# Optimization experiments

Hardware: AMD Instinct MI355X
Metric: run time of the kernel (lower is better)

Reference implementation:

```python
"""One inference step (DEPTH layers) of a Hymba-style hybrid decoder with adaLN conditioning.

Each layer: x += gate(c) * W_out[ NSA(h) * silu(z_a) ++ ShortConv(h) * silu(z_c) ],
h = RMSNorm(x) * (1 + scale(c)) + shift(c), where ONE combined input projection W_in
produces every head group's inputs (NSA q, three K/V pairs and branch gates; conv h, B, C;
the two SiLU gate paths). A final RMSNorm follows the stack.
NSA = compressed-block + gathered top-k selected-block + sliding-window attention (GQA),
combined by sigmoid gates, with a shared T5 relative-position bias (32 buckets per head).
ShortConv = B * causal_depthwise_conv3(C * h).

Inputs: x_prompt (BATCH, SEQ, D_MODEL), x_sample (DEC_BATCH, DEC_SEQ, D_MODEL),
  cache_{k,v}_{cmp,slc} (DEPTH, N_POOL, PAGE_SIZE, N_KV, HEAD_DIM)   paged, past K/V
  cache_{k,v}_win (DEPTH, DEC_BATCH, min(WINDOW, PAST_LEN), N_KV, HEAD_DIM)  window buffer
  state_conv (DEPTH, DEC_BATCH, CONV_W-1, D_CONV)   last conv-input rows
  page_table (DEC_BATCH, PAST_LEN // PAGE_SIZE) int32, c_prompt (BATCH, D_MODEL),
  c_sample (DEC_BATCH, D_MODEL), then weights.
Output tuple:
  y_prompt (BATCH, SEQ, D_MODEL), y_sample (DEC_BATCH, DEC_SEQ, D_MODEL),
  prompt: k_cmp, v_cmp, k_slc, v_slc (DEPTH, BATCH, SEQ, N_KV, HEAD_DIM),
          k_win, v_win (DEPTH, BATCH, min(WINDOW, SEQ), N_KV, HEAD_DIM),
          conv (DEPTH, BATCH, CONV_W-1, D_CONV),
  sample: k_cmp, v_cmp, k_slc, v_slc (DEPTH, DEC_BATCH, DEC_SEQ, N_KV, HEAD_DIM) new rows,
          k_win, v_win (DEPTH, DEC_BATCH, min(WINDOW, PAST_LEN), N_KV, HEAD_DIM) updated buffers,
          conv (DEPTH, DEC_BATCH, CONV_W-1, D_CONV) updated buffer.
"""
import math
import jax, jax.numpy as jnp
from jax import lax
import numpy as np

D_MODEL = 1024
BATCH = 4
SEQ = 8192
DEPTH = 1
DEC_BATCH = 32
DEC_SEQ = 4
PAST_LEN = 16384
PAGE_SIZE = 128

EXPAND = 2
D_MIX = EXPAND * D_MODEL
D_ATTN = D_MIX // 2
D_CONV = D_MIX - D_ATTN
HEAD_DIM = 64
N_HEADS = D_ATTN // HEAD_DIM
N_KV = 2
HPG = N_HEADS // N_KV
D_KV = N_KV * HEAD_DIM
BLK = 64
N_SEL = 16
WINDOW = 512
CMP_HID = 2 * HEAD_DIM
CONV_W = 3
N_BUCKETS = 32
MAX_DIST = 128
Q_BLOCK = 128
EPS = 1e-6
NEG = -1e30
PROJ_SIZES = (D_ATTN, D_KV, D_KV, D_KV, D_KV, D_KV, D_KV, 3 * N_HEADS, D_CONV, D_CONV, D_CONV, D_MIX)
D_IN = sum(PROJ_SIZES)


def rmsnorm(x, g):
    xf = x.astype(jnp.float32)
    y = xf * lax.rsqrt(jnp.mean(xf * xf, axis=-1, keepdims=True) + EPS)
    return (y * g.astype(jnp.float32)).astype(x.dtype)


def t5_bucket(dist):
    n = jnp.maximum(dist, 0)
    max_exact = N_BUCKETS // 2
    nf = jnp.maximum(n, max_exact).astype(jnp.float32)
    large = max_exact + (jnp.log(nf / max_exact) / math.log(MAX_DIST / max_exact)
                         * (N_BUCKETS - max_exact)).astype(jnp.int32)
    return jnp.where(n < max_exact, n, jnp.minimum(large, N_BUCKETS - 1))


def masked_softmax(logits, mask):
    p = jax.nn.softmax(jnp.where(mask, logits.astype(jnp.float32), NEG), axis=-1)
    return p * jnp.any(mask, axis=-1, keepdims=True)


def split_proj(u):
    offs = np.cumsum((0,) + PROJ_SIZES)
    return [u[..., int(offs[i]):int(offs[i + 1])] for i in range(len(PROJ_SIZES))]


def modulate_project(x, c, ada_w, ada_b, norm_g, w_in):
    shift, scale, gate = jnp.split(c @ ada_w + ada_b, 3, axis=-1)
    h = rmsnorm(x, norm_g) * (1 + scale[:, None, :]) + shift[:, None, :]
    return split_proj(h @ w_in), gate


def kv_heads(t):
    return t.reshape(t.shape[0], t.shape[1], N_KV, HEAD_DIM)


def compress(kv, pe, w1, w2):
    b, l, g, d = kv.shape
    blocks = kv.reshape(b, l // BLK, BLK, g, d) + pe[None, None, :, None, :]
    flat = blocks.transpose(0, 1, 3, 2, 4).reshape(b, l // BLK, g, BLK * d)
    return jax.nn.silu(flat @ w1) @ w2


def to_blocks(k):
    b, l, g, d = k.shape
    return k.reshape(b, l // BLK, BLK, g, d).transpose(0, 3, 1, 2, 4)


def nsa_attend(q, gts, q_pos, k_cmp, v_cmp, k_sel, v_sel, k_win, v_win, win_pos, rel_bias):
    qs = q * (HEAD_DIM ** -0.5)
    nb = k_cmp.shape[1]
    blk_start = jnp.arange(nb, dtype=jnp.int32) * BLK
    blk_end = blk_start + BLK - 1
    tab = rel_bias.reshape(N_BUCKETS, N_KV, HPG)
    d_cmp = q_pos[:, None] - blk_end[None, :]
    m_cmp = d_cmp >= 0
    lg = jnp.einsum('bqghd,bngd->bghqn', qs, k_cmp) + tab[t5_bucket(d_cmp)].transpose(2, 3, 0, 1)
    p_cmp = masked_softmax(lg, m_cmp)
    o_cmp = jnp.einsum('bghqn,bngd->bqghd', p_cmp.astype(v_cmp.dtype), v_cmp)
    imp = p_cmp.sum(axis=2)
    score = jnp.where(m_cmp, imp, jnp.where(blk_start[None, :] <= q_pos[:, None], 2.0, -1.0))
    top_s, idx = lax.top_k(score, min(N_SEL, nb))
    gather = jax.vmap(jax.vmap(lambda kb, ix: kb[ix]))
    ks = gather(k_sel, idx)
    vs = gather(v_sel, idx)
    s_pos = idx[..., None] * BLK + jnp.arange(BLK, dtype=jnp.int32)
    d_sel = q_pos[None, None, :, None, None] - s_pos
    m_sel = (d_sel >= 0) & (top_s[..., None] >= 0)
    b_sel = jax.vmap(lambda tb, bk: tb[bk], in_axes=(1, 1), out_axes=1)(tab, t5_bucket(d_sel))
    lg = jnp.einsum('bqghd,bgqnkd->bghqnk', qs, ks) + b_sel.transpose(0, 1, 5, 2, 3, 4)
    shp = lg.shape
    p_sel = masked_softmax(lg.reshape(shp[:4] + (-1,)), m_sel.reshape(m_sel.shape[:3] + (-1,))[:, :, None])
    o_sel = jnp.einsum('bghqnk,bgqnkd->bqghd', p_sel.reshape(shp).astype(vs.dtype), vs)
    d_win = q_pos[:, None] - win_pos[None, :]
    m_win = (d_win >= 0) & (d_win <= WINDOW) & (win_pos[None, :] >= 0)
    lg = jnp.einsum('bqghd,bwgd->bghqw', qs, k_win) + tab[t5_bucket(d_win)].transpose(2, 3, 0, 1)
    p_win = masked_softmax(lg, m_win)
    o_win = jnp.einsum('bghqw,bwgd->bqghd', p_win.astype(v_win.dtype), v_win)
    g = jax.nn.sigmoid(gts.astype(jnp.float32)).astype(q.dtype)[..., None]
    return g[:, :, 0] * o_cmp + g[:, :, 1] * o_sel + g[:, :, 2] * o_win


def nsa_prompt(q, gts, kc, vc, ksl, vsl, kw, vw, cmpw, rel_bias):
    b, s = q.shape[:2]
    k_cmp, v_cmp = compress(kc, *cmpw[:3]), compress(vc, *cmpw[3:])
    k_sel, v_sel = to_blocks(ksl), to_blocks(vsl)
    pad = ((0, 0), (WINDOW, 0), (0, 0), (0, 0))
    kw_pad, vw_pad = jnp.pad(kw, pad), jnp.pad(vw, pad)

    def q_block(i):
        s0 = i * Q_BLOCK
        qb = lax.dynamic_slice_in_dim(q, s0, Q_BLOCK, axis=1)
        gb = lax.dynamic_slice_in_dim(gts, s0, Q_BLOCK, axis=1)
        kwb = lax.dynamic_slice_in_dim(kw_pad, s0, WINDOW + Q_BLOCK, axis=1)
        vwb = lax.dynamic_slice_in_dim(vw_pad, s0, WINDOW + Q_BLOCK, axis=1)
        q_pos = s0 + jnp.arange(Q_BLOCK, dtype=jnp.int32)
        w_pos = s0 - WINDOW + jnp.arange(WINDOW + Q_BLOCK, dtype=jnp.int32)
        return nsa_attend(qb, gb, q_pos, k_cmp, v_cmp, k_sel, v_sel, kwb, vwb, w_pos, rel_bias)

    o = lax.map(q_block, jnp.arange(s // Q_BLOCK, dtype=jnp.int32))
    return jnp.moveaxis(o, 0, 1).reshape(b, s, D_ATTN)


def nsa_sample(q, gts, kc, vc, ksl, vsl, kw, vw, past_kc, past_vc, past_ks, past_vs,
               buf_kw, buf_vw, cmpw, rel_bias):
    b, t = q.shape[:2]
    past = past_kc.shape[1]
    pad_len = (-(past + t)) % BLK

    def full(p, n):
        return jnp.pad(jnp.concatenate([p, n], axis=1), ((0, 0), (0, pad_len), (0, 0), (0, 0)))

    k_cmp, v_cmp = compress(full(past_kc, kc), *cmpw[:3]), compress(full(past_vc, vc), *cmpw[3:])
    k_sel, v_sel = to_blocks(full(past_ks, ksl)), to_blocks(full(past_vs, vsl))
    k_win = jnp.concatenate([buf_kw, kw], axis=1)
    v_win = jnp.concatenate([buf_vw, vw], axis=1)
    q_pos = past + jnp.arange(t, dtype=jnp.int32)
    w_pos = past - buf_kw.shape[1] + jnp.arange(buf_kw.shape[1] + t, dtype=jnp.int32)
    o = nsa_attend(q, gts, q_pos, k_cmp, v_cmp, k_sel, v_sel, k_win, v_win, w_pos, rel_bias)
    return o.reshape(b, t, D_ATTN)


def short_conv(u_pad, w):
    t = u_pad.shape[1] - (CONV_W - 1)
    return sum(w[k] * u_pad[:, k:k + t] for k in range(CONV_W))


def merge_output(x, gate, o_attn, y_conv, z, w_out):
    z_a, z_c = z[..., :D_ATTN], z[..., D_ATTN:]
    o = jnp.concatenate([o_attn * jax.nn.silu(z_a), y_conv * jax.nn.silu(z_c)], axis=-1) @ w_out
    return x + gate[:, None, :] * o


def gather_pages(cache, page_table):
    g = cache[page_table]
    return g.reshape(g.shape[0], g.shape[1] * g.shape[2], g.shape[3], g.shape[4])


def setup_inputs(seed: int = 0) -> dict:
    key = jax.random.key(seed)
    ks = jax.random.split(key, 32)
    n_pages = PAST_LEN // PAGE_SIZE
    n_used = DEC_BATCH * n_pages
    n_pool = n_used + n_used // 4
    win_buf = min(WINDOW, PAST_LEN)

    def nrm(k, shape, s=1.0):
        return s * jax.random.normal(k, shape, jnp.float32)

    page_table = jax.random.permutation(ks[0], n_pool)[:n_used].reshape(DEC_BATCH, n_pages).astype(jnp.int32)
    kv_page = (DEPTH, n_pool, PAGE_SIZE, N_KV, HEAD_DIM)
    kv_win = (DEPTH, DEC_BATCH, win_buf, N_KV, HEAD_DIM)
    return {
        "x_prompt": nrm(ks[1], (BATCH, SEQ, D_MODEL)),
        "x_sample": nrm(ks[2], (DEC_BATCH, DEC_SEQ, D_MODEL)),
        "cache_k_cmp": nrm(ks[3], kv_page),
        "cache_v_cmp": nrm(ks[4], kv_page),
        "cache_k_slc": nrm(ks[5], kv_page),
        "cache_v_slc": nrm(ks[6], kv_page),
        "cache_k_win": nrm(ks[7], kv_win),
        "cache_v_win": nrm(ks[8], kv_win),
        "state_conv": nrm(ks[9], (DEPTH, DEC_BATCH, CONV_W - 1, D_CONV)),
        "page_table": page_table,
        "c_prompt": nrm(ks[10], (BATCH, D_MODEL)),
        "c_sample": nrm(ks[11], (DEC_BATCH, D_MODEL)),
        "ada_w": nrm(ks[12], (DEPTH, D_MODEL, 3 * D_MODEL), 0.5 * D_MODEL ** -0.5),
        "ada_b": nrm(ks[13], (DEPTH, 3 * D_MODEL), 0.02),
        "norm_g": 1.0 + nrm(ks[14], (DEPTH, D_MODEL), 0.02),
        "w_in": nrm(ks[15], (DEPTH, D_MODEL, D_IN), D_MODEL ** -0.5),
        "cmp_pe_k": nrm(ks[16], (DEPTH, BLK, HEAD_DIM), 0.1),
        "cmp_w1_k": nrm(ks[17], (DEPTH, BLK * HEAD_DIM, CMP_HID), (BLK * HEAD_DIM) ** -0.5),
        "cmp_w2_k": nrm(ks[18], (DEPTH, CMP_HID, HEAD_DIM), CMP_HID ** -0.5),
        "cmp_pe_v": nrm(ks[19], (DEPTH, BLK, HEAD_DIM), 0.1),
        "cmp_w1_v": nrm(ks[20], (DEPTH, BLK * HEAD_DIM, CMP_HID), (BLK * HEAD_DIM) ** -0.5),
        "cmp_w2_v": nrm(ks[21], (DEPTH, CMP_HID, HEAD_DIM), CMP_HID ** -0.5),
        "conv_w": nrm(ks[22], (DEPTH, CONV_W, D_CONV), 0.5),
        "w_out": nrm(ks[23], (DEPTH, D_MIX, D_MODEL), D_MIX ** -0.5),
        "rel_bias": nrm(ks[24], (N_BUCKETS, N_HEADS), 0.5),
        "final_g": 1.0 + nrm(ks[25], (D_MODEL,), 0.02),
    }


def reference(x_prompt, x_sample, cache_k_cmp, cache_v_cmp, cache_k_slc, cache_v_slc,
              cache_k_win, cache_v_win, state_conv, page_table, c_prompt, c_sample,
              ada_w, ada_b, norm_g, w_in, cmp_pe_k, cmp_w1_k, cmp_w2_k, cmp_pe_v, cmp_w1_v,
              cmp_w2_v, conv_w, w_out, rel_bias, final_g):
    xp, xs = x_prompt, x_sample
    prompt_states, sample_states = [], []
    for l in range(DEPTH):
        cmpw = (cmp_pe_k[l], cmp_w1_k[l], cmp_w2_k[l], cmp_pe_v[l], cmp_w1_v[l], cmp_w2_v[l])
        (q, kc, vc, ksl, vsl, kw, vw, gts, hc, bc, cc, z), gate = modulate_project(
            xp, c_prompt, ada_w[l], ada_b[l], norm_g[l], w_in[l])
        b, s = q.shape[:2]
        q = q.reshape(b, s, N_KV, HPG, HEAD_DIM)
        gts = gts.reshape(b, s, 3, N_KV, HPG)
        kc, vc, ksl, vsl, kw, vw = (kv_heads(t) for t in (kc, vc, ksl, vsl, kw, vw))
        o_attn = nsa_prompt(q, gts, kc, vc, ksl, vsl, kw, vw, cmpw, rel_bias)
        u = cc * hc
        y_conv = bc * short_conv(jnp.pad(u, ((0, 0), (CONV_W - 1, 0), (0, 0))), conv_w[l])
        xp = merge_output(xp, gate, o_attn, y_conv, z, w_out[l])
        w_keep = min(WINDOW, s)
        prompt_states.append((kc, vc, ksl, vsl, kw[:, -w_keep:], vw[:, -w_keep:], u[:, -(CONV_W - 1):]))
        (q, kc, vc, ksl, vsl, kw, vw, gts, hc, bc, cc, z), gate = modulate_project(
            xs, c_sample, ada_w[l], ada_b[l], norm_g[l], w_in[l])
        b, t = q.shape[:2]
        q = q.reshape(b, t, N_KV, HPG, HEAD_DIM)
        gts = gts.reshape(b, t, 3, N_KV, HPG)
        kc, vc, ksl, vsl, kw, vw = (kv_heads(a) for a in (kc, vc, ksl, vsl, kw, vw))
        buf_kw, buf_vw = cache_k_win[l], cache_v_win[l]
        o_attn = nsa_sample(q, gts, kc, vc, ksl, vsl, kw, vw,
                            gather_pages(cache_k_cmp[l], page_table), gather_pages(cache_v_cmp[l], page_table),
                            gather_pages(cache_k_slc[l], page_table), gather_pages(cache_v_slc[l], page_table),
                            buf_kw, buf_vw, cmpw, rel_bias)
        u = cc * hc
        u_pad = jnp.concatenate([state_conv[l].astype(u.dtype), u], axis=1)
        y_conv = bc * short_conv(u_pad, conv_w[l])
        xs = merge_output(xs, gate, o_attn, y_conv, z, w_out[l])
        nbuf = buf_kw.shape[1]
        new_kw = jnp.concatenate([buf_kw, kw], axis=1)[:, -nbuf:]
        new_vw = jnp.concatenate([buf_vw, vw], axis=1)[:, -nbuf:]
        sample_states.append((kc, vc, ksl, vsl, new_kw, new_vw, u_pad[:, -(CONV_W - 1):]))
    y_prompt = rmsnorm(xp, final_g)
    y_sample = rmsnorm(xs, final_g)
    p_kc, p_vc, p_ks, p_vs, p_kw, p_vw, p_cv = (jnp.stack(a) for a in zip(*prompt_states))
    s_kc, s_vc, s_ks, s_vs, s_kw, s_vw, s_cv = (jnp.stack(a) for a in zip(*sample_states))
    return (y_prompt, y_sample, p_kc, p_vc, p_ks, p_vs, p_kw, p_vw, p_cv,
            s_kc, s_vc, s_ks, s_vs, s_kw, s_vw, s_cv)
```

## Files before the change

kernel.hip:

```cpp
#include <hip/hip_runtime.h>
#include <cstdio>
#include <cstdint>

#define LAS __attribute__((address_space(3)))
#define GAS __attribute__((address_space(1)))
typedef unsigned short bf16_t;
typedef short bf16x8 __attribute__((ext_vector_type(8)));
typedef float f32x4 __attribute__((ext_vector_type(4)));
typedef unsigned u32x4 __attribute__((ext_vector_type(4)));
typedef unsigned u32x2 __attribute__((ext_vector_type(2)));

constexpr int DM = 1024, SEQ = 8192, NB = 4, DB = 32, DS = 4, PAST = 16384;
constexpr int NPR = NB * SEQ;
constexpr int NSR = DB * DS;
constexpr int MROWS = 33024;
constexpr int DIN = 6960, NIN_PAD = 7168, DMIX = 2048;
constexpr int C_Q = 0, C_KV = 1024, C_G = 1792, C_HC = 1840, C_BC = 2864, C_CC = 3888, C_ZA = 4912, C_ZC = 5936;
constexpr float LOG2E = 1.4426950408889634f;
constexpr float QSCALE = 0.125f * LOG2E;
constexpr float EPS = 1e-6f;
constexpr float NEG_INF = -__builtin_inff();

constexpr size_t O_YP = 0;
constexpr size_t O_YS = O_YP + (size_t)NPR * DM;
constexpr size_t O_PKC = O_YS + (size_t)NSR * DM;
constexpr size_t SZ_PKV = (size_t)NPR * 128;
constexpr size_t O_PKW = O_PKC + 4 * SZ_PKV;
constexpr size_t SZ_PW = (size_t)NB * 512 * 128;
constexpr size_t O_PCV = O_PKW + 2 * SZ_PW;
constexpr size_t O_SKC = O_PCV + (size_t)NB * 2 * 1024;
constexpr size_t SZ_SKV = (size_t)NSR * 128;
constexpr size_t O_SKW = O_SKC + 4 * SZ_SKV;
constexpr size_t SZ_SW = (size_t)DB * 512 * 128;
constexpr size_t O_SCV = O_SKW + 2 * SZ_SW;
constexpr size_t O_END = O_SCV + (size_t)DB * 2 * 1024;
static_assert(O_END == 55320576, "output size");

constexpr size_t MiB = 1u << 20;
constexpr size_t WS_CTL = 0, CTL_ZERO_BYTES = 1 * MiB;
constexpr size_t WS_MOD = 1 * MiB;
constexpr size_t WS_BT = 1 * MiB + 512 * 1024;
constexpr size_t WS_B1 = WS_BT + 16384;
constexpr size_t WS_WINT = 2 * MiB;
constexpr size_t WS_WOUTT = 18 * MiB;
constexpr size_t WS_W1T = 22 * MiB;
constexpr size_t WS_KCMPP = 24 * MiB;
constexpr size_t WS_VCMPT = 24 * MiB + 512 * 1024;
constexpr size_t WS_KCMPS = 25 * MiB;
constexpr size_t WS_VCMPS = 29 * MiB;
constexpr size_t WS_G = 33 * MiB;
constexpr size_t WS_RSQ = 40 * MiB;
constexpr size_t WS_H = 48 * MiB;
constexpr size_t WS_Q = 114 * MiB;
constexpr size_t WS_SZA = 179 * MiB;
constexpr size_t WS_U = 244 * MiB;
constexpr size_t WS_BCZ = 309 * MiB;
constexpr size_t WS_OWIN = 374 * MiB;
constexpr size_t WS_A2 = 439 * MiB;
constexpr size_t WS_KC = 568 * MiB;
constexpr size_t WS_VC = 576 * MiB, WS_KSL = 584 * MiB, WS_KW = 592 * MiB, WS_VSLT = 600 * MiB, WS_VWT = 608 * MiB;
constexpr size_t WS_END = 616 * MiB;

constexpr int LDS_CTL = 153600;
constexpr int LDS_BYTES = 153600 + 1024;

__device__ __forceinline__ unsigned pk_bf16(float lo, float hi) { unsigned r; asm("v_cvt_pk_bf16_f32 %0, %1, %2" : "=v"(r) : "v"(lo), "v"(hi)); return r; }
__device__ __forceinline__ float bf2f(unsigned short b) { return __uint_as_float(((unsigned)b) << 16); }
__device__ __forceinline__ float bflo(unsigned w) { return __uint_as_float(w << 16); }
__device__ __forceinline__ float bfhi(unsigned w) { return __uint_as_float(w & 0xffff0000u); }
__device__ __forceinline__ float fexp2(float x) { return __builtin_amdgcn_exp2f(x); }
__device__ __forceinline__ float frcp(float x) { return __builtin_amdgcn_rcpf(x); }
__device__ __forceinline__ float sigmoidf_(float x) { return frcp(1.f + fexp2(-LOG2E * x)); }
__device__ __forceinline__ float siluf_(float x) { return x * sigmoidf_(x); }
__device__ __forceinline__ float wave_sum(float v) {
#pragma unroll
    for (int o = 1; o < 64; o <<= 1) v += __shfl_xor(v, o);
    return v;
}
__device__ __forceinline__ float wave_max(float v) {
#pragma unroll
    for (int o = 1; o < 64; o <<= 1) v = fmaxf(v, __shfl_xor(v, o));
    return v;
}

__device__ __forceinline__ float xmax_16_32(float m) {
    auto a = __builtin_amdgcn_permlane16_swap(__float_as_uint(m), __float_as_uint(m), false, false); m = fmaxf(__uint_as_float(a[0]), __uint_as_float(a[1]));
    auto b = __builtin_amdgcn_permlane32_swap(__float_as_uint(m), __float_as_uint(m), false, false); return fmaxf(__uint_as_float(b[0]), __uint_as_float(b[1]));
}
__device__ __forceinline__ float xsum_16_32(float m) {
    auto a = __builtin_amdgcn_permlane16_swap(__float_as_uint(m), __float_as_uint(m), false, false); m = __uint_as_float(a[0]) + __uint_as_float(a[1]);
    auto b = __builtin_amdgcn_permlane32_swap(__float_as_uint(m), __float_as_uint(m), false, false); return __uint_as_float(b[0]) + __uint_as_float(b[1]);
}
__device__ __forceinline__ float dpp_sum8(float v) {
    v += __uint_as_float(__builtin_amdgcn_update_dpp(0, __float_as_uint(v), 0xB1, 0xf, 0xf, false));
    v += __uint_as_float(__builtin_amdgcn_update_dpp(0, __float_as_uint(v), 0x4E, 0xf, 0xf, false));
    v += __uint_as_float(__builtin_amdgcn_update_dpp(0, __float_as_uint(v), 0x141, 0xf, 0xf, false));
    return v;
}
#define LDS_WAIT() asm volatile("s_waitcnt lgkmcnt(0)" ::: "memory")
#define VM_WAIT() asm volatile("s_waitcnt vmcnt(0)" ::: "memory")

#define XB_TMO      128
#define XB_XCNT(j)  (256  + 64 * (j))
#define XB_XSUB(j)  (1280 + 64 * (j))
#define XB_XGEN(j)  (2304 + 64 * (j))
#define XB_TOP      3328
#define XB_TOPGEN   3392
#define XCD_BAR_WORDS 3456
#define XB_SPIN_CAP (1u << 18)
__device__ __forceinline__ unsigned xb_ld(unsigned* p)              { return __hip_atomic_load(p, __ATOMIC_RELAXED, __HIP_MEMORY_SCOPE_AGENT); }
__device__ __forceinline__ unsigned xb_add(unsigned* p, unsigned v) { return __hip_atomic_fetch_add(p, v, __ATOMIC_RELAXED, __HIP_MEMORY_SCOPE_AGENT); }
__device__ __forceinline__ unsigned xb_xcc_id() { return (unsigned)__builtin_amdgcn_s_getreg((3 << 11) | 20) & 0xFu; }
#define XB_SPIN(cond, bar) do { unsigned _sp = 0; while (cond) { __builtin_amdgcn_s_sleep(1); \
    if ((++_sp & 255u) == 0u) { if (xb_ld(&(bar)[XB_TMO])) break; if (_sp > XB_SPIN_CAP) { atomicAdd(&(bar)[XB_TMO], 1u); break; } } } } while (0)
struct XcdBarrier { unsigned* bar; unsigned x; volatile LAS unsigned* st; };
__device__ __forceinline__ XcdBarrier xcd_barrier_post(unsigned* bar, volatile LAS unsigned* st) {
    XcdBarrier b; b.bar = bar; b.x = xb_xcc_id(); b.st = st;
    if (threadIdx.x == 0) (void)xb_add(&bar[XB_XCNT(b.x)], 1u);
    return b;
}
__device__ __forceinline__ void xcd_barrier_complete(unsigned* bar, unsigned x, unsigned& nloc, unsigned& nx) {
    const unsigned G = gridDim.x * gridDim.y * gridDim.z;
    unsigned sum, cnt, mine, sp = 0u;
    for (;;) {
        sum = 0u; cnt = 0u; mine = 0u;
#pragma unroll
        for (unsigned j = 0; j < 16; ++j) { const unsigned c = xb_ld(&bar[XB_XCNT(j)]); sum += c; cnt += (c > 0u) ? 1u : 0u; mine = (j == x) ? c : mine; }
        if (sum == G) break;
        __builtin_amdgcn_s_sleep(1);
        if ((++sp & 255u) == 0u) { if (xb_ld(&bar[XB_TMO])) break; if (sp > XB_SPIN_CAP) { atomicAdd(&bar[XB_TMO], 1u); break; } }
    }
    nloc = mine > 0u ? mine : 1u; nx = cnt > 0u ? cnt : 1u;
}
__device__ __forceinline__ void xcd_barrier(const XcdBarrier& b) {
    asm volatile("s_waitcnt vmcnt(0)" ::: "memory");
    __syncthreads();
    if (threadIdx.x == 0) {
        unsigned* bar = b.bar;
        __builtin_amdgcn_s_waitcnt(0);
        unsigned nloc = b.st[0], nx = b.st[1];
        if (nloc == 0u) { xcd_barrier_complete(bar, b.x, nloc, nx); b.st[0] = nloc; b.st[1] = nx; }
        const unsigned old = xb_add(&bar[XB_XSUB(b.x)], 1u);
        const unsigned gen = old / nloc;
        if (old + 1u == (gen + 1u) * nloc) {
            __builtin_amdgcn_fence(__ATOMIC_RELEASE, "agent");
            asm volatile("s_waitcnt vmcnt(0)" ::: "memory");
            const unsigned og = xb_add(&bar[XB_TOP], 1u);
            const unsigned tg = og / nx;
            if (og + 1u == (tg + 1u) * nx) xb_add(&bar[XB_TOPGEN], 1u);
            else XB_SPIN(xb_ld(&bar[XB_TOPGEN]) == tg, bar);
            __builtin_amdgcn_fence(__ATOMIC_ACQUIRE, "agent");
            xb_add(&bar[XB_XGEN(b.x)], 1u);
            asm volatile("s_waitcnt vmcnt(0)" ::: "memory");
        } else {
            XB_SPIN(xb_ld(&bar[XB_XGEN(b.x)]) == gen, bar);
            __builtin_amdgcn_fence(__ATOMIC_ACQUIRE, "agent");
            asm volatile("s_waitcnt vmcnt(0)" ::: "memory");
        }
    }
    __syncthreads();
}

namespace pg8 {
constexpr int BM = 256, BK = 64, HALF = 128, HTB = HALF * BK * 2, STAGE_BYTES = 8 * HTB, NXCD = 8, WGM = 8;
__host__ __device__ __forceinline__ int lds_byte(int r, int c) { const int st = (r >> 4) * 2 + (c >> 5), rr = r & 15, cc = c & 31, ob = rr * 64 + cc * 2; return st * 1024 + (ob ^ (((ob >> 9) & 1) << 5)); }
__host__ __device__ __forceinline__ void stage_rc(int b, int& R, int& C) { const int st = b / 1024, sb = b % 1024, swz = sb ^ (((sb >> 9) & 1) << 5); R = (st >> 1) * 16 + swz / 64; C = (st & 1) * 32 + (swz % 64) / 2; }
struct Unit { int pm, pn; };
struct Gemm { const bf16_t* A; const bf16_t* Bt; int M, N, K; };
struct StaticOrder {
    int nM, nN, nwg, G, c;
    __host__ __device__ void init(int M, int N, int G_, int c_) { nM = M / BM; nN = N / BM; nwg = nM * nN; G = G_; c = c_; }
    __host__ __device__ bool next(int i, Unit& u) const {
        const long L = (long)i * G + c; if (L >= nwg) return false;
        int wgid = (int)L; { const int q = nwg / NXCD, r = nwg % NXCD, xcd = wgid % NXCD, off = wgid / NXCD; wgid = (xcd < r ? xcd * (q + 1) : r * (q + 1) + (xcd - r) * q) + off; }
        const int nig = WGM * nN, gid = wgid / nig, fm = gid * WGM, gsz = (nM - fm) < WGM ? (nM - fm) : WGM;
        u.pm = fm + ((wgid % nig) % gsz); u.pn = (wgid % nig) / gsz; return true;
    }
    __device__ __forceinline__ void a_ready(const Unit&) const {}
    __device__ __forceinline__ void done(const Unit&) const {}
};
template <class Epi, class Sched, bool ALIGN_EPI = false, bool SP2 = false>
__device__ __forceinline__ void gemm_phase(LAS unsigned char* lds, const Gemm g, const Sched& S, const Epi& E) {
    const int tid = threadIdx.x, wid = __builtin_amdgcn_readfirstlane(tid >> 6), lane = tid & 63, wr = wid >> 2, wc = wid & 3, fr = lane & 15, fq = lane >> 4;
    const int K = g.K, nt = K / BK;
    unsigned voffA[2], voffB[2];
#pragma unroll
    for (int i = 0; i < 2; ++i) { int R, C; stage_rc(tid * 16 + i * 8192, R, C); voffA[i] = (unsigned)(R * K + C) * 2u; voffB[i] = (unsigned)(R * K + C) * 2u; }
    const size_t kstep = (size_t)(BK * 2);
    const size_t hstep = (size_t)HALF * K * 2;
    const size_t tstep = 2 * hstep;
    const unsigned ldsw = (unsigned)wid * 1024u;
    const int aoff = lds_byte(wr * 64 + fr, fq * 8), boff = lds_byte(wc * 32 + fr, fq * 8);
#define PG8_SA(b, h) (((b) * 2 + (h)) * HTB)
#define PG8_SB(b, h) ((4 + (b) * 2 + (h)) * HTB)
#define PG8_STAGE(bufoff, gbase, voff) do { _Pragma("unroll") for (int _i = 0; _i < 2; ++_i) \
        __builtin_amdgcn_global_load_lds((const unsigned*)((const char*)(gbase) + (voff)[_i]), (LAS unsigned*)(lds + (bufoff) + ldsw + _i * 8192), 16, 0, 0); } while (0)
#define PG8_LDA(dst, b, h) do { _Pragma("unroll") for (int m = 0; m < 4; ++m) _Pragma("unroll") for (int k = 0; k < 2; ++k) dst[m][k] = *(const LAS bf16x8*)(lds + PG8_SA(b, h) + aoff + m * 2048 + k * 1024); } while (0)
#define PG8_LDB(dst, b, h) do { _Pragma("unroll") for (int n = 0; n < 2; ++n) _Pragma("unroll") for (int k = 0; k < 2; ++k) dst[n][k] = *(const LAS bf16x8*)(lds + PG8_SB(b, h) + boff + n * 2048 + k * 1024); } while (0)
#define PG8_MMA(ai, bj, At, Bt) do { __builtin_amdgcn_s_setprio(1); _Pragma("unroll") for (int m = 0; m < 4; ++m) _Pragma("unroll") for (int n = 0; n < 2; ++n) _Pragma("unroll") for (int k = 0; k < 2; ++k) \
        acc[ai][bj][m][n] = __builtin_amdgcn_mfma_f32_16x16x32_bf16(Bt[n][k], At[m][k], acc[ai][bj][m][n], 0, 0, 0); __builtin_amdgcn_s_setprio(0); } while (0)
#define PG8_WAIT_V(n) asm volatile("s_waitcnt vmcnt(" #n ")" ::: "memory")
#define PG8_WAIT_L(n) asm volatile("s_waitcnt lgkmcnt(" #n ")" ::: "memory")
#define PG8_BAR __builtin_amdgcn_s_barrier()
#define PG8_SCHED __builtin_amdgcn_sched_barrier(0)
    Unit cur, nxt; int ui = 0;
    if (!S.next(0, cur)) return;
    f32x4 acc[2][2][4][2];
#pragma unroll
    for (int a = 0; a < 2; ++a)
#pragma unroll
        for (int b = 0; b < 2; ++b)
#pragma unroll
            for (int m = 0; m < 4; ++m)
#pragma unroll
                for (int n = 0; n < 2; ++n) acc[a][b][m][n] = (f32x4){0.f, 0.f, 0.f, 0.f};
    bf16x8 At[4][2], B0[2][2], B1[2][2];
    const char* cA = (const char*)g.A + (size_t)cur.pm * tstep; const char* cB = (const char*)g.Bt + (size_t)cur.pn * tstep;
    S.a_ready(cur);
    if constexpr (SP2) {
        PG8_STAGE(PG8_SB(0, 0), cB, voffB); PG8_STAGE(PG8_SB(0, 1), cB + hstep, voffB); PG8_STAGE(PG8_SA(0, 0), cA, voffA); PG8_STAGE(PG8_SA(0, 1), cA + hstep, voffA);
        if (wr == 1) PG8_BAR;
        PG8_WAIT_V(2); PG8_BAR;
        PG8_STAGE(PG8_SB(1, 0), cB + kstep, voffB); PG8_STAGE(PG8_SA(1, 0), cA + kstep, voffA); PG8_STAGE(PG8_SB(1, 1), cB + hstep + kstep, voffB);
        PG8_WAIT_V(6); PG8_BAR;
    } else {
        PG8_STAGE(PG8_SB(0, 0), cB, voffB); PG8_STAGE(PG8_SA(0, 0), cA, voffA); PG8_STAGE(PG8_SB(0, 1), cB + hstep, voffB); PG8_STAGE(PG8_SA(0, 1), cA + hstep, voffA);
        if (wr == 1) PG8_BAR;
        PG8_WAIT_V(4); PG8_BAR;
        PG8_STAGE(PG8_SB(1, 0), cB + kstep, voffB); PG8_STAGE(PG8_SA(1, 0), cA + kstep, voffA); PG8_STAGE(PG8_SB(1, 1), cB + hstep + kstep, voffB);
        PG8_WAIT_V(6); PG8_BAR;
    }
    for (;;) {
        const bool has_next = S.next(ui + 1, nxt);
        const char* nA = has_next ? (const char*)g.A + (size_t)nxt.pm * tstep : cA; const char* nB = has_next ? (const char*)g.Bt + (size_t)nxt.pn * tstep : cB;
        for (int t = 0; t < nt; t += 2) {
            const bool last = (t == nt - 2);
            const char* a1 = cA + (size_t)(t + 1) * kstep;
            const char* a2 = last ? nA : cA + (size_t)(t + 2) * kstep; const char* b2 = last ? nB : cB + (size_t)(t + 2) * kstep;
            const char* a3 = a2 + kstep; const char* b3 = b2 + kstep;
            if (last && has_next) S.a_ready(nxt);
            if constexpr (SP2) {
            PG8_LDB(B0, 0, 0); PG8_LDB(B1, 0, 1); PG8_SCHED; PG8_LDA(At, 0, 0); PG8_STAGE(PG8_SA(1, 1), a1 + hstep, voffA);
            PG8_WAIT_V(8); PG8_WAIT_L(0); PG8_BAR; PG8_MMA(0, 0, At, B0); PG8_MMA(0, 1, At, B1); PG8_BAR; PG8_SCHED;
            PG8_LDA(At, 0, 1); PG8_STAGE(PG8_SB(0, 0), b2, voffB); PG8_STAGE(PG8_SB(0, 1), b2 + hstep, voffB); PG8_STAGE(PG8_SA(0, 0), a2, voffA);
            PG8_WAIT_V(8); PG8_WAIT_L(0); PG8_BAR; PG8_MMA(1, 0, At, B0); PG8_MMA(1, 1, At, B1); PG8_BAR; PG8_SCHED;
            PG8_LDB(B0, 1, 0); PG8_LDB(B1, 1, 1); PG8_SCHED; PG8_LDA(At, 1, 0); PG8_STAGE(PG8_SA(0, 1), a2 + hstep, voffA);
            PG8_WAIT_V(8); PG8_WAIT_L(0); PG8_BAR; PG8_MMA(0, 0, At, B0); PG8_MMA(0, 1, At, B1); PG8_BAR; PG8_SCHED;
            PG8_LDA(At, 1, 1); PG8_STAGE(PG8_SB(1, 0), b3, voffB); PG8_STAGE(PG8_SB(1, 1), b3 + hstep, voffB); PG8_STAGE(PG8_SA(1, 0), a3, voffA);
            PG8_WAIT_V(8); PG8_WAIT_L(0); PG8_BAR; PG8_MMA(1, 0, At, B0); PG8_MMA(1, 1, At, B1); PG8_BAR; PG8_SCHED;
            } else {
            PG8_LDB(B0, 0, 0); PG8_SCHED; PG8_LDA(At, 0, 0); PG8_STAGE(PG8_SA(1, 1), a1 + hstep, voffA);
            PG8_WAIT_L(8); PG8_BAR; PG8_WAIT_L(0); PG8_MMA(0, 0, At, B0); PG8_BAR; PG8_SCHED;
            PG8_LDB(B1, 0, 1); PG8_STAGE(PG8_SB(0, 0), b2, voffB);
            PG8_BAR; PG8_WAIT_L(0); PG8_MMA(0, 1, At, B1); PG8_BAR;
            PG8_LDA(At, 0, 1); PG8_STAGE(PG8_SA(0, 0), a2, voffA);
            PG8_BAR; PG8_WAIT_L(0); PG8_MMA(1, 0, At, B0); PG8_BAR; PG8_SCHED;
            PG8_STAGE(PG8_SB(0, 1), b2 + hstep, voffB);
            PG8_WAIT_V(6); PG8_BAR; PG8_MMA(1, 1, At, B1); PG8_BAR;
            PG8_LDB(B0, 1, 0); PG8_SCHED; PG8_LDA(At, 1, 0); PG8_STAGE(PG8_SA(0, 1), a2 + hstep, voffA);
            PG8_WAIT_L(8); PG8_BAR; PG8_WAIT_L(0); PG8_MMA(0, 0, At, B0); PG8_BAR; PG8_SCHED;
            PG8_LDB(B1, 1, 1); PG8_STAGE(PG8_SB(1, 0), b3, voffB);
            PG8_BAR; PG8_WAIT_L(0); PG8_MMA(0, 1, At, B1); PG8_BAR;
            PG8_LDA(At, 1, 1); PG8_STAGE(PG8_SA(1, 0), a3, voffA);
            PG8_BAR; PG8_WAIT_L(0); PG8_MMA(1, 0, At, B0); PG8_BAR; PG8_SCHED;
            PG8_STAGE(PG8_SB(1, 1), b3 + hstep, voffB);
            PG8_WAIT_V(6); PG8_BAR; PG8_MMA(1, 1, At, B1); PG8_BAR;
            }
        }
        if constexpr (ALIGN_EPI) { if (wr == 0) PG8_BAR; }
        E(acc, cur, wr, wc, fr, fq); S.done(cur);
        if (!has_next) break;
#pragma unroll
        for (int a = 0; a < 2; ++a)
#pragma unroll
            for (int b = 0; b < 2; ++b)
#pragma unroll
                for (int m = 0; m < 4; ++m)
#pragma unroll
                    for (int n = 0; n < 2; ++n) acc[a][b][m][n] = (f32x4){0.f, 0.f, 0.f, 0.f};
        cur = nxt; cA = nA; cB = nB; ++ui;
        if constexpr (ALIGN_EPI) { if (wr == 1) PG8_BAR; }
    }
    PG8_WAIT_V(0);
    if constexpr (!ALIGN_EPI) { if (wr == 0) PG8_BAR; }
    PG8_BAR;
#undef PG8_SA
#undef PG8_SB
#undef PG8_STAGE
#undef PG8_LDA
#undef PG8_LDB
#undef PG8_MMA
#undef PG8_WAIT_V
#undef PG8_WAIT_L
#undef PG8_BAR
#undef PG8_SCHED
}
}

struct Args {
    const float* x_prompt; const float* x_sample;
    const float* cache_k_cmp; const float* cache_v_cmp; const float* cache_k_slc; const float* cache_v_slc;
    const float* cache_k_win; const float* cache_v_win; const float* state_conv; const int* page_table;
    const float* c_prompt; const float* c_sample; const float* ada_w; const float* ada_b; const float* norm_g; const float* w_in;
    const float* cmp_pe_k; const float* cmp_w1_k; const float* cmp_w2_k; const float* cmp_pe_v; const float* cmp_w1_v; const float* cmp_w2_v;
    const float* conv_w; const float* w_out; const float* rel_bias; const float* final_g;
    float* out; unsigned char* ws; int ph_lo, ph_hi;
};
struct Frame {
    LAS unsigned char* lds; int tid, lane, wave, G, bid;
};

__host__ __device__ __forceinline__ int vslot32(int kk) { return kk < 16 ? 8 * (kk >> 2) + (kk & 3) : 8 * ((kk - 16) >> 2) + 4 + (kk & 3); }
__host__ __device__ __forceinline__ int inv_perm32(int lo) { return 16 * ((lo >> 2) & 1) + 4 * (lo >> 3) + (lo & 3); }

__device__ __forceinline__ void transpose_item(const float* W, int ldw, int src0, int nvalid, bf16_t* WT, int K, int dst0, bool perm, int k0, LAS float* scr, int lane) {
    const int c = lane & 31;
#pragma unroll 8
    for (int i = 0; i < 32; ++i) { const int kk = 2 * i + (lane >> 5); scr[kk * 33 + c] = (c < nvalid) ? W[(size_t)(k0 + kk) * ldw + src0 + c] : 0.f; }
    LDS_WAIT(); asm volatile("" ::: "memory");
    const int c8 = lane & 7;
#pragma unroll
    for (int j = 0; j < 4; ++j) { const int n = (lane >> 3) + 8 * j; const LAS float* s = scr + (8 * c8) * 33 + n;
        u32x4 o; o.x = pk_bf16(s[0 * 33], s[1 * 33]); o.y = pk_bf16(s[2 * 33], s[3 * 33]); o.z = pk_bf16(s[4 * 33], s[5 * 33]); o.w = pk_bf16(s[6 * 33], s[7 * 33]);
        const int dn = perm ? inv_perm32(n) : n;
        *(u32x4*)(WT + (size_t)(dst0 + dn) * K + k0 + 8 * c8) = o; }
    LDS_WAIT(); asm volatile("" ::: "memory");
}
__device__ __forceinline__ void win_group_src(int pg, int& src0, int& nvalid) {
    const int pn = pg >> 3, bj = (pg >> 2) & 1, wc = pg & 3; nvalid = 32;
    if (pn < 4) src0 = C_Q + 256 * pn + 128 * bj + 32 * wc;
    else if (pn < 8) src0 = C_ZA + 256 * (pn - 4) + 128 * bj + 32 * wc;
    else if (pn < 11) src0 = C_KV + 128 * (2 * (pn - 8) + bj) + 32 * wc;
    else if (pn == 11) { src0 = C_G + 32 * wc; nvalid = bj ? 0 : (wc == 0 ? 32 : (wc == 1 ? 16 : 0)); if (nvalid == 0) src0 = 0; }
    else if (pn < 20) src0 = (bj ? C_CC : C_HC) + 128 * (pn - 12) + 32 * wc;
    else src0 = (bj ? C_ZC : C_BC) + 128 * (pn - 20) + 32 * wc;
}

__device__ __forceinline__ void p0a(const Args& a, Frame& F) {
    unsigned char* ws = a.ws;
    {
        LAS float* scr = (LAS float*)(F.lds + F.wave * 8704);
        const int gw = F.bid * 8 + F.wave, NGW = F.G * 8;
        constexpr int I_IN = 224 * 16, I_OUT = 32 * 32, I_W1 = 4 * 64;
        constexpr int NITEMS = I_IN + I_OUT + 2 * I_W1;
        for (int it = gw; it < NITEMS; it += NGW) {
            int r = it;
            if (r < I_IN) { const int pg = r >> 4, kb = r & 15; int src0, nv; win_group_src(pg, src0, nv);
                transpose_item(a.w_in, DIN, src0, nv, (bf16_t*)(ws + WS_WINT), DM, pg * 32, true, kb * 64, scr, F.lane); continue; }
            r -= I_IN;
            if (r < I_OUT) { const int pg = r >> 5, kb = r & 31;
                transpose_item(a.w_out, DM, pg * 32, 32, (bf16_t*)(ws + WS_WOUTT), DMIX, pg * 32, true, kb * 64, scr, F.lane); continue; }
            r -= I_OUT;
            const int kv = r >= I_W1; if (kv) r -= I_W1;
            { const int pg = r >> 6, kb = r & 63;
              transpose_item(kv ? a.cmp_w1_v : a.cmp_w1_k, 128, pg * 32, 32, (bf16_t*)(ws + WS_W1T) + (size_t)kv * 128 * 4096, 4096, pg * 32, false, kb * 64, scr, F.lane); }
        }
    }
    __syncthreads();
    {
        LAS float* CS = (LAS float*)(F.lds) + F.wave * (18 * 128);
        LAS float* RED = (LAS float*)(F.lds + 73728);
        float* MOD = (float*)(ws + WS_MOD);
        for (int job = F.bid; job < 96; job += F.G) {
            const int cg = job >> 1, rh = job & 1, n = cg * 64 + F.lane, kb = F.wave * 128;
            for (int i = F.lane; i < 18 * 128; i += 64) { const int r = rh * 18 + i / 128, k = kb + (i & 127);
                CS[i] = (r < 4) ? a.c_prompt[r * DM + k] : a.c_sample[(r - 4) * DM + k]; }
            LDS_WAIT(); asm volatile("" ::: "memory");
            float acc[18];
#pragma unroll
            for (int r = 0; r < 18; ++r) acc[r] = 0.f;
            for (int k16 = 0; k16 < 128; k16 += 16) {
                float wv[16];
#pragma unroll
                for (int i = 0; i < 16; ++i) wv[i] = a.ada_w[(size_t)(kb + k16 + i) * 3072 + n];
#pragma unroll
                for (int q = 0; q < 4; ++q)
#pragma unroll
                    for (int r = 0; r < 18; ++r) { const f32x4 c4 = *(const LAS f32x4*)(CS + r * 128 + k16 + 4 * q); acc[r] += c4.x * wv[4 * q] + c4.y * wv[4 * q + 1] + c4.z * wv[4 * q + 2] + c4.w * wv[4 * q + 3]; }
            }
#pragma unroll
            for (int r = 0; r < 18; ++r) RED[(F.wave * 18 + r) * 64 + F.lane] = acc[r];
            __syncthreads();
            for (int o = F.tid; o < 18 * 64; o += 512) { const int r = o >> 6, l = o & 63; float s = 0.f;
#pragma unroll
                for (int w = 0; w < 8; ++w) s += RED[(w * 18 + r) * 64 + l];
                MOD[(rh * 18 + r) * 3072 + cg * 64 + l] = s + a.ada_b[cg * 64 + l]; }
            __syncthreads();
        }
    }
    if (F.bid == F.G - 3) {
        float* BT = (float*)(ws + WS_BT);
        for (int i = F.tid; i < 129 * 16; i += 512) { const int d = i >> 4, hh = i & 15; int bk;
            if (d < 16) bk = d; else { int lg = 16 + (int)(log((double)d / 16.0) / log(8.0) * 16.0); bk = lg < 31 ? lg : 31; }
            BT[i] = a.rel_bias[bk * 16 + hh] * LOG2E; }
    }
    {
        const size_t per = (size_t)508 * 128 / 4;
        const size_t total = 2 * DB * per;
        for (size_t i = (size_t)F.bid * 512 + F.tid; i < total; i += (size_t)F.G * 512) {
            const int t = (int)(i / (DB * per)); const size_t r = i % (DB * per); const int sb = (int)(r / per); const size_t o = r % per;
            const f32x4* src = (const f32x4*)((t ? a.cache_v_win : a.cache_k_win) + ((size_t)sb * 512 + 4) * 128) + o;
            f32x4* dst = (f32x4*)(a.out + O_SKW + (size_t)t * SZ_SW + (size_t)sb * 512 * 128) + o;
            *dst = *src;
        }
    }
}

__device__ __forceinline__ void p0b_rows(const Args& a, Frame& F) {
    const float* MOD = (const float*)(a.ws + WS_MOD); bf16_t* H = (bf16_t*)(a.ws + WS_H);
    const int gw = F.bid * 8 + F.wave, NGW = F.G * 8;
    for (int row = gw; row < MROWS; row += NGW) {
        unsigned long long* o8 = (unsigned long long*)(H + (size_t)row * DM) + F.lane;
        if (row >= NPR + NSR) {
#pragma unroll
            for (int j = 0; j < 4; ++j) o8[64 * j] = 0ull;
            continue; }
        const float* xr; int mr;
        if (row < NPR) { xr = a.x_prompt + (size_t)row * DM; mr = row >> 13; } else { xr = a.x_sample + (size_t)(row - NPR) * DM; mr = 4 + ((row - NPR) >> 2); }
        const f32x4* x4 = (const f32x4*)xr + F.lane;
        f32x4 v[4]; float s = 0.f;
#pragma unroll
        for (int j = 0; j < 4; ++j) { v[j] = x4[64 * j]; s += (v[j].x * v[j].x + v[j].y * v[j].y) + (v[j].z * v[j].z + v[j].w * v[j].w); }
        const float rstd = 1.f / sqrtf(wave_sum(s) * (1.f / DM) + EPS);
        const float* shift = MOD + (size_t)mr * 3072; const float* scale = shift + 1024;
#pragma unroll
        for (int j = 0; j < 4; ++j) { const int c = 4 * F.lane + 256 * j;
            const f32x4 g = *(const f32x4*)(a.norm_g + c), sc = *(const f32x4*)(scale + c), sh = *(const f32x4*)(shift + c);
            const f32x4 y = (v[j] * rstd * g) * (sc + 1.f) + sh;
            o8[64 * j] = (unsigned long long)pk_bf16(y.x, y.y) | ((unsigned long long)pk_bf16(y.z, y.w) << 32); }
    }
}

struct EpiIn {
    float* out; unsigned char* ws;
    __device__ __forceinline__ void operator()(const f32x4 (&acc)[2][2][4][2], const pg8::Unit& u, int wr, int wc, int fr, int fq) const {
        const int pn = u.pn, lc0 = wc * 32 + fq * 8;
#pragma unroll
        for (int ai = 0; ai < 2; ++ai)
#pragma unroll
            for (int m = 0; m < 4; ++m) {
                const int row = u.pm * 256 + ai * 128 + wr * 64 + m * 16 + fr;
                if (row >= NPR + NSR) continue;
                const f32x4 a0 = acc[ai][0][m][0], a1 = acc[ai][0][m][1], b0 = acc[ai][1][m][0], b1 = acc[ai][1][m][1];
                if (pn < 4) {
                    bf16_t* d = (bf16_t*)(ws + WS_Q) + (size_t)row * DM + 256 * pn + lc0;
                    u32x4 w0, w1;
                    w0.x = pk_bf16(a0.x * QSCALE, a0.y * QSCALE); w0.y = pk_bf16(a0.z * QSCALE, a0.w * QSCALE); w0.z = pk_bf16(a1.x * QSCALE, a1.y * QSCALE); w0.w = pk_bf16(a1.z * QSCALE, a1.w * QSCALE);
                    w1.x = pk_bf16(b0.x * QSCALE, b0.y * QSCALE); w1.y = pk_bf16(b0.z * QSCALE, b0.w * QSCALE); w1.z = pk_bf16(b1.x * QSCALE, b1.y * QSCALE); w1.w = pk_bf16(b1.z * QSCALE, b1.w * QSCALE);
                    *(u32x4*)d = w0; *(u32x4*)(d + 128) = w1;
                } else if (pn < 8) {
                    bf16_t* d = (bf16_t*)(ws + WS_SZA) + (size_t)row * DM + 256 * (pn - 4) + lc0;
                    u32x4 w0, w1;
                    w0.x = pk_bf16(siluf_(a0.x), siluf_(a0.y)); w0.y = pk_bf16(siluf_(a0.z), siluf_(a0.w)); w0.z = pk_bf16(siluf_(a1.x), siluf_(a1.y)); w0.w = pk_bf16(siluf_(a1.z), siluf_(a1.w));
                    w1.x = pk_bf16(siluf_(b0.x), siluf_(b0.y)); w1.y = pk_bf16(siluf_(b0.z), siluf_(b0.w)); w1.z = pk_bf16(siluf_(b1.x), siluf_(b1.y)); w1.w = pk_bf16(siluf_(b1.z), siluf_(b1.w));
                    *(u32x4*)d = w0; *(u32x4*)(d + 128) = w1;
                } else if (pn < 11) {
#pragma unroll
                    for (int bj = 0; bj < 2; ++bj) {
                        const int ti = 2 * (pn - 8) + bj; const f32x4 v0 = bj ? b0 : a0, v1 = bj ? b1 : a1;
                        float* fo = nullptr;
                        if (row < NPR) {
                            const int s = row & (SEQ - 1), b = row >> 13;
                            if (ti < 4) fo = out + O_PKC + (size_t)ti * SZ_PKV + (size_t)row * 128 + lc0;
                            else if (s >= SEQ - 512) fo = out + O_PKW + (size_t)(ti - 4) * SZ_PW + ((size_t)b * 512 + (s - (SEQ - 512))) * 128 + lc0;
                            if (ti == 0 || ti == 1 || ti == 2 || ti == 4) {
                                const size_t base = ti == 0 ? WS_KC : ti == 1 ? WS_VC : ti == 2 ? WS_KSL : WS_KW;
                                u32x4 w; w.x = pk_bf16(v0.x, v0.y); w.y = pk_bf16(v0.z, v0.w); w.z = pk_bf16(v1.x, v1.y); w.w = pk_bf16(v1.z, v1.w);
                                *(u32x4*)((bf16_t*)(ws + base) + (size_t)row * 128 + lc0) = w;
                            } else {
                                bf16_t* vt = (bf16_t*)(ws + (ti == 3 ? WS_VSLT : WS_VWT));
                                const int g = lc0 >> 6, d0 = lc0 & 63, blk = s >> 6, kk = s & 63, slot = (kk & 32) + vslot32(kk & 31);
                                bf16_t* p = vt + (((size_t)(b * 2 + g) * 128 + blk) * 64 + d0) * 64 + slot;
                                const unsigned w0 = pk_bf16(v0.x, v0.y), w1 = pk_bf16(v0.z, v0.w), w2 = pk_bf16(v1.x, v1.y), w3 = pk_bf16(v1.z, v1.w);
                                p[0] = (bf16_t)w0; p[64] = (bf16_t)(w0 >> 16); p[128] = (bf16_t)w1; p[192] = (bf16_t)(w1 >> 16);
                                p[256] = (bf16_t)w2; p[320] = (bf16_t)(w2 >> 16); p[384] = (bf16_t)w3; p[448] = (bf16_t)(w3 >> 16);
                            }
                        } else {
                            const int sr = row - NPR, sb = sr >> 2, t = sr & 3;
                            if (ti < 4) fo = out + O_SKC + (size_t)ti * SZ_SKV + (size_t)sr * 128 + lc0;
                            else fo = out + O_SKW + (size_t)(ti - 4) * SZ_SW + ((size_t)sb * 512 + 508 + t) * 128 + lc0;
                        }
                        if (fo) { *(f32x4*)fo = v0; *(f32x4*)(fo + 4) = v1; }
                    }
                } else if (pn == 11) {
                    if (lc0 < 48) { float* d = (float*)(ws + WS_G) + (size_t)row * 48 + lc0;
                        *(f32x4*)d = (f32x4){sigmoidf_(a0.x), sigmoidf_(a0.y), sigmoidf_(a0.z), sigmoidf_(a0.w)};
                        *(f32x4*)(d + 4) = (f32x4){sigmoidf_(a1.x), sigmoidf_(a1.y), sigmoidf_(a1.z), sigmoidf_(a1.w)}; }
                } else if (pn < 20) {
                    const int ch = 128 * (pn - 12) + lc0; const f32x4 u0 = a0 * b0, u1 = a1 * b1;
                    u32x4 w; w.x = pk_bf16(u0.x, u0.y); w.y = pk_bf16(u0.z, u0.w); w.z = pk_bf16(u1.x, u1.y); w.w = pk_bf16(u1.z, u1.w);
                    *(u32x4*)((bf16_t*)(ws + WS_U) + (size_t)row * DM + ch) = w;
                    float* fo = nullptr;
                    if (row < NPR) { const int s = row & (SEQ - 1); if (s >= SEQ - 2) fo = out + O_PCV + ((size_t)(row >> 13) * 2 + (s - (SEQ - 2))) * 1024 + ch; }
                    else { const int sr = row - NPR, t = sr & 3; if (t >= 2) fo = out + O_SCV + ((size_t)(sr >> 2) * 2 + (t - 2)) * 1024 + ch; }
                    if (fo) { *(f32x4*)fo = u0; *(f32x4*)(fo + 4) = u1; }
                } else {
                    const int ch = 128 * (pn - 20) + lc0;
                    u32x4 w; w.x = pk_bf16(a0.x * siluf_(b0.x), a0.y * siluf_(b0.y)); w.y = pk_bf16(a0.z * siluf_(b0.z), a0.w * siluf_(b0.w));
                    w.z = pk_bf16(a1.x * siluf_(b1.x), a1.y * siluf_(b1.y)); w.w = pk_bf16(a1.z * siluf_(b1.z), a1.w * siluf_(b1.w));
                    *(u32x4*)((bf16_t*)(ws + WS_BCZ) + (size_t)row * DM + ch) = w;
                }
            }
    }
};

struct EpiOut {
    float* out; unsigned char* ws; const float* x_prompt; const float* x_sample;
    __device__ __forceinline__ void operator()(const f32x4 (&acc)[2][2][4][2], const pg8::Unit& u, int wr, int wc, int fr, int fq) const {
        const int pn = u.pn, lc0 = wc * 32 + fq * 8; const float* MOD = (const float*)(ws + WS_MOD); float* RSQ = (float*)(ws + WS_RSQ);
#pragma unroll
        for (int ai = 0; ai < 2; ++ai)
#pragma unroll
            for (int m = 0; m < 4; ++m) {
                const int row = u.pm * 256 + ai * 128 + wr * 64 + m * 16 + fr;
                const bool valid = row < NPR + NSR; float ss = 0.f;
                if (valid) {
                    const float* xr; float* yr; int mr;
                    if (row < NPR) { xr = x_prompt + (size_t)row * DM; yr = out + O_YP + (size_t)row * DM; mr = row >> 13; }
                    else { xr = x_sample + (size_t)(row - NPR) * DM; yr = out + O_YS + (size_t)(row - NPR) * DM; mr = 4 + ((row - NPR) >> 2); }
                    const float* gate = MOD + (size_t)mr * 3072 + 2048;
#pragma unroll
                    for (int bj = 0; bj < 2; ++bj)
#pragma unroll
                        for (int n = 0; n < 2; ++n) { const int c = 256 * pn + 128 * bj + lc0 + 4 * n;
                            const f32x4 o = *(const f32x4*)(xr + c) + *(const f32x4*)(gate + c) * acc[ai][bj][m][n];
                            ss += (o.x * o.x + o.y * o.y) + (o.z * o.z + o.w * o.w);
                            *(f32x4*)(yr + c) = o; }
                }
                ss += __shfl_xor(ss, 16); ss += __shfl_xor(ss, 32);
                if (valid && fq == 0) RSQ[(size_t)row * 16 + pn * 4 + wc] = ss;
            }
    }
};

__device__ __forceinline__ void p5_rows(const Args& a, Frame& F) {
    const float* RSQ = (const float*)(a.ws + WS_RSQ);
    const int gw = F.bid * 8 + F.wave, NGW = F.G * 8;
    for (int row = gw; row < NPR + NSR; row += NGW) {
        float s = (F.lane < 16) ? RSQ[(size_t)row * 16 + F.lane] : 0.f;
        s = wave_sum(s);
        const float rstd = 1.f / sqrtf(s * (1.f / DM) + EPS);
        f32x4* y4 = (f32x4*)(row < NPR ? a.out + O_YP + (size_t)row * DM : a.out + O_YS + (size_t)(row - NPR) * DM) + F.lane;
#pragma unroll
        for (int j = 0; j < 4; ++j) { const f32x4 g = *((const f32x4*)a.final_g + F.lane + 64 * j); y4[64 * j] = y4[64 * j] * rstd * g; }
    }
}

__device__ __forceinline__ void conv_rows(const Args& a, Frame& F) {
    const bf16_t* U = (const bf16_t*)(a.ws + WS_U); const bf16_t* BCZ = (const bf16_t*)(a.ws + WS_BCZ); bf16_t* A2 = (bf16_t*)(a.ws + WS_A2);
    const size_t total = (size_t)(NPR + NSR) * 128;
    for (size_t i = (size_t)F.bid * 512 + F.tid; i < total; i += (size_t)F.G * 512) {
        const int row = (int)(i >> 7), c = (int)(i & 127) * 8;
        float um2[8], um1[8], u0[8], bz[8];
        { const u32x4 w = *(const u32x4*)(U + (size_t)row * DM + c); u0[0] = bflo(w.x); u0[1] = bfhi(w.x); u0[2] = bflo(w.y); u0[3] = bfhi(w.y); u0[4] = bflo(w.z); u0[5] = bfhi(w.z); u0[6] = bflo(w.w); u0[7] = bfhi(w.w); }
        { const u32x4 w = *(const u32x4*)(BCZ + (size_t)row * DM + c); bz[0] = bflo(w.x); bz[1] = bfhi(w.x); bz[2] = bflo(w.y); bz[3] = bfhi(w.y); bz[4] = bflo(w.z); bz[5] = bfhi(w.z); bz[6] = bflo(w.w); bz[7] = bfhi(w.w); }
        int t; const float* st = nullptr;
        if (row < NPR) t = row & (SEQ - 1); else { t = (row - NPR) & 3; st = a.state_conv + (size_t)((row - NPR) >> 2) * 2 * 1024 + c; }
        if (t >= 1) { const u32x4 w = *(const u32x4*)(U + (size_t)(row - 1) * DM + c); um1[0] = bflo(w.x); um1[1] = bfhi(w.x); um1[2] = bflo(w.y); um1[3] = bfhi(w.y); um1[4] = bflo(w.z); um1[5] = bfhi(w.z); um1[6] = bflo(w.w); um1[7] = bfhi(w.w); }
        else if (st) {
#pragma unroll
            for (int j = 0; j < 8; ++j) um1[j] = st[1024 + j]; }
        else {
#pragma unroll
            for (int j = 0; j < 8; ++j) um1[j] = 0.f; }
        if (t >= 2) { const u32x4 w = *(const u32x4*)(U + (size_t)(row - 2) * DM + c); um2[0] = bflo(w.x); um2[1] = bfhi(w.x); um2[2] = bflo(w.y); um2[3] = bfhi(w.y); um2[4] = bflo(w.z); um2[5] = bfhi(w.z); um2[6] = bflo(w.w); um2[7] = bfhi(w.w); }
        else if (st) {
#pragma unroll
            for (int j = 0; j < 8; ++j) um2[j] = st[(t == 1 ? 1024 : 0) + j]; }
        else {
#pragma unroll
            for (int j = 0; j < 8; ++j) um2[j] = 0.f; }
        float r[8];
#pragma unroll
        for (int j = 0; j < 8; ++j) r[j] = (a.conv_w[c + j] * um2[j] + a.conv_w[1024 + c + j] * um1[j] + a.conv_w[2048 + c + j] * u0[j]) * bz[j];
        u32x4 o; o.x = pk_bf16(r[0], r[1]); o.y = pk_bf16(r[2], r[3]); o.z = pk_bf16(r[4], r[5]); o.w = pk_bf16(r[6], r[7]);
        *(u32x4*)(A2 + (size_t)row * DMIX + 1024 + c) = o;
    }
}
__device__ __forceinline__ void a2_zero_pad(const Args& a, Frame& F) {
    bf16_t* A2 = (bf16_t*)(a.ws + WS_A2) + (size_t)(NPR + NSR) * DMIX;
    const size_t total = (size_t)(MROWS - NPR - NSR) * DMIX / 8;
    for (size_t i = (size_t)F.bid * 512 + F.tid; i < total; i += (size_t)F.G * 512) *(u32x4*)(A2 + i * 8) = (u32x4){0u, 0u, 0u, 0u};
}

template <int MODE> __device__ __forceinline__ void compress_unit(const Args& a, Frame& F, int kv, int tl) {
    LAS unsigned char* L = F.lds;
    constexpr int PITCH = 72, STG = 128 * PITCH * 2;
    const int tid = F.tid, lane = F.lane, w = F.wave, r16 = lane & 15, kq = lane >> 4;
    const int R = tid >> 2, c4 = tid & 3;
    const float* srcf = nullptr; const bf16_t* srcb = nullptr;
    if (MODE == 0) { const int sb = tl >> 2, blk = (tl & 3) * 64 + (R >> 1), g = R & 1; const int page = a.page_table[sb * 128 + (blk >> 1)];
        srcf = (kv ? a.cache_v_cmp : a.cache_k_cmp) + (((size_t)page * 128 + (blk & 1) * 64) * 2 + g) * 64 + c4 * 16; }
    else { const int GR = tl * 128 + R, bblk = GR >> 1, g = GR & 1, b = bblk >> 7, blk = bblk & 127;
        srcb = (const bf16_t*)(a.ws + (kv ? WS_VC : WS_KC)) + ((size_t)(b * SEQ + blk * 64)) * 128 + g * 64 + c4 * 16; }
    const bf16_t* wsrc = (const bf16_t*)(a.ws + WS_W1T) + (size_t)kv * 128 * 4096 + (size_t)R * 4096 + c4 * 16;
    const int wm = w >> 1, wn = w & 1;
    f32x4 acc[2][4];
#pragma unroll
    for (int i = 0; i < 2; ++i)
#pragma unroll
        for (int j = 0; j < 4; ++j) acc[i][j] = (f32x4){0.f, 0.f, 0.f, 0.f};
    u32x4 ra[2], rb[2];
    const float* pe = (kv ? a.cmp_pe_v : a.cmp_pe_k) + c4 * 16;
    auto load = [&](int ks) {
        const f32x4* pp = (const f32x4*)(pe + ks * 64); const f32x4 e0 = pp[0], e1 = pp[1], e2 = pp[2], e3 = pp[3];
        f32x4 v0, v1, v2, v3;
        if (MODE == 0) { const f32x4* p = (const f32x4*)(srcf + (size_t)ks * 128); v0 = p[0]; v1 = p[1]; v2 = p[2]; v3 = p[3]; }
        else { const u32x4* p = (const u32x4*)(srcb + (size_t)ks * 128); const u32x4 w0 = p[0], w1 = p[1];
            v0 = (f32x4){bflo(w0.x), bfhi(w0.x), bflo(w0.y), bfhi(w0.y)}; v1 = (f32x4){bflo(w0.z), bfhi(w0.z), bflo(w0.w), bfhi(w0.w)};
            v2 = (f32x4){bflo(w1.x), bfhi(w1.x), bflo(w1.y), bfhi(w1.y)}; v3 = (f32x4){bflo(w1.z), bfhi(w1.z), bflo(w1.w), bfhi(w1.w)}; }
        v0 = v0 + e0; v1 = v1 + e1; v2 = v2 + e2; v3 = v3 + e3;
        ra[0] = (u32x4){pk_bf16(v0.x, v0.y), pk_bf16(v0.z, v0.w), pk_bf16(v1.x, v1.y), pk_bf16(v1.z, v1.w)};
        ra[1] = (u32x4){pk_bf16(v2.x, v2.y), pk_bf16(v2.z, v2.w), pk_bf16(v3.x, v3.y), pk_bf16(v3.z, v3.w)};
        const u32x4* q = (const u32x4*)(wsrc + ks * 64); rb[0] = q[0]; rb[1] = q[1];
    };
    auto store = [&](int st) {
        LAS unsigned char* pa = L + st * STG + (R * PITCH + c4 * 16) * 2; LAS unsigned char* pb = L + 2 * STG + st * STG + (R * PITCH + c4 * 16) * 2;
        *(LAS u32x4*)pa = ra[0]; *(LAS u32x4*)(pa + 16) = ra[1]; *(LAS u32x4*)pb = rb[0]; *(LAS u32x4*)(pb + 16) = rb[1];
    };
    load(0); store(0); __syncthreads();
    for (int ks = 0; ks < 64; ++ks) {
        const int st = ks & 1;
        if (ks + 1 < 64) load(ks + 1);
        LAS const unsigned char* As = L + st * STG; LAS const unsigned char* Bs = L + 2 * STG + st * STG;
#pragma unroll
        for (int s = 0; s < 2; ++s) {
            bf16x8 af[2], bfr[4];
#pragma unroll
            for (int mi = 0; mi < 2; ++mi) af[mi] = *(const LAS bf16x8*)(As + ((32 * wm + 16 * mi + r16) * PITCH + 32 * s + 8 * kq) * 2);
#pragma unroll
            for (int ni = 0; ni < 4; ++ni) bfr[ni] = *(const LAS bf16x8*)(Bs + ((64 * wn + 16 * ni + r16) * PITCH + 32 * s + 8 * kq) * 2);
#pragma unroll
            for (int mi = 0; mi < 2; ++mi)
#pragma unroll
                for (int ni = 0; ni < 4; ++ni) acc[mi][ni] = __builtin_amdgcn_mfma_f32_16x16x32_bf16(af[mi], bfr[ni], acc[mi][ni], 0, 0, 0);
        }
        if (ks + 1 < 64) store(st ^ 1);
        __syncthreads();
    }
    LAS float* HID = (LAS float*)L; LAS float* W2s = (LAS float*)(L + 67584);
#pragma unroll
    for (int mi = 0; mi < 2; ++mi)
#pragma unroll
        for (int ni = 0; ni < 4; ++ni) { const int col = 64 * wn + 16 * ni + r16;
#pragma unroll
            for (int r = 0; r < 4; ++r) HID[(32 * wm + 16 * mi + 4 * kq + r) * 132 + col] = siluf_(acc[mi][ni][r]); }
    { const f32x4* w2 = (const f32x4*)(kv ? a.cmp_w2_v : a.cmp_w2_k);
#pragma unroll
      for (int i = 0; i < 4; ++i) ((LAS f32x4*)W2s)[tid + 512 * i] = w2[tid + 512 * i]; }
    __syncthreads();
    {
        float o[16];
#pragma unroll
        for (int j = 0; j < 16; ++j) o[j] = 0.f;
        for (int n = 0; n < 128; ++n) { const float h = HID[R * 132 + n]; const LAS f32x4* wr = (const LAS f32x4*)(W2s + n * 64 + c4 * 16);
#pragma unroll
            for (int q = 0; q < 4; ++q) { const f32x4 wv = wr[q]; o[4 * q] += h * wv.x; o[4 * q + 1] += h * wv.y; o[4 * q + 2] += h * wv.z; o[4 * q + 3] += h * wv.w; } }
        if (MODE == 0) { const int sb = tl >> 2, blk = (tl & 3) * 64 + (R >> 1), g = R & 1;
            float* d = (float*)(a.ws + (kv ? WS_VCMPS : WS_KCMPS)) + ((size_t)(sb * 2 + g) * 256 + blk) * 64 + c4 * 16;
#pragma unroll
            for (int q = 0; q < 4; ++q) *(f32x4*)(d + 4 * q) = (f32x4){o[4 * q], o[4 * q + 1], o[4 * q + 2], o[4 * q + 3]}; }
        else { const int GR = tl * 128 + R, bblk = GR >> 1, g = GR & 1, b = bblk >> 7, blk = bblk & 127;
            if (kv == 0) { bf16_t* d = (bf16_t*)(a.ws + WS_KCMPP) + ((size_t)(b * 2 + g) * 128 + blk) * 64 + c4 * 16;
                *(u32x4*)d = (u32x4){pk_bf16(o[0], o[1]), pk_bf16(o[2], o[3]), pk_bf16(o[4], o[5]), pk_bf16(o[6], o[7])};
                *(u32x4*)(d + 8) = (u32x4){pk_bf16(o[8], o[9]), pk_bf16(o[10], o[11]), pk_bf16(o[12], o[13]), pk_bf16(o[14], o[15])}; }
            else { bf16_t* d = (bf16_t*)(a.ws + WS_VCMPT) + ((size_t)(b * 2 + g) * 64 + c4 * 16) * 128 + (blk & ~31) + vslot32(blk & 31);
#pragma unroll
                for (int j = 0; j < 16; ++j) d[(size_t)j * 128] = (bf16_t)(pk_bf16(o[j], 0.f) & 0xffffu); } }
    }
    __syncthreads();
}

__device__ __forceinline__ int swz_off(int row, int chunk) { return row * 128 + ((chunk ^ (row & 7)) << 4); }
constexpr int NST = 4, STB = 16384;
__device__ __forceinline__ void tile_dma(const bf16_t* Kbg, const bf16_t* Vtbg, int j, LAS unsigned char* stage, int w, int lane) {
    const int c = w * 64 + lane, row = c >> 3, sc = (c & 7) ^ (row & 7);
    __builtin_amdgcn_global_load_lds((const unsigned*)(Kbg + (size_t)(64 * j + row) * 128 + sc * 8), (LAS unsigned*)(stage + w * 1024), 16, 0, 0);
    __builtin_amdgcn_global_load_lds((const unsigned*)(Vtbg + (size_t)j * 4096 + row * 64 + sc * 8), (LAS unsigned*)(stage + 8192 + w * 1024), 16, 0, 0);
}
__device__ __forceinline__ void tile_wait(int ahead) {
    if (ahead >= 2) asm volatile("s_waitcnt vmcnt(4)" ::: "memory"); else if (ahead == 1) asm volatile("s_waitcnt vmcnt(2)" ::: "memory"); else asm volatile("s_waitcnt vmcnt(0)" ::: "memory");
}
__device__ __forceinline__ void build_xt(const Args& a, Frame& F, int off, int DMAX, int NE, int DLIM, int g) {
    const float* BT = (const float*)(a.ws + WS_BT); LAS float* d = (LAS float*)(F.lds + off);
    for (int i = F.tid; i < NE * 8; i += 512) { const int dd = DMAX - (i >> 3); d[i] = (dd < 0 || dd > DLIM) ? NEG_INF : BT[(dd > 128 ? 128 : dd) * 16 + g * 8 + (i & 7)]; }
}
constexpr float LAZY_THR = 20.f;
template <int DMAX, bool COLSEL>
__device__ __forceinline__ void pair_tile(f32x4 (&O)[4], float& mrun, float& lrun, const bf16x8 (&Qf)[2], LAS const unsigned char* Kt, LAS const unsigned char* Vt,
                                          LAS const float* XT, int r16, int kq, bool colsel, int dbase, int hh) {
    const int dbc = dbase < DMAX ? dbase : DMAX;
    LAS const float* bp = XT + (4 * kq - dbc + DMAX) * 8 + (hh & 7);
    bf16x8 kf[4][2], vf[4][2]; f32x4 bs[4];
#pragma unroll
    for (int m = 0; m < 4; ++m)
#pragma unroll
        for (int s = 0; s < 2; ++s) kf[m][s] = *(const LAS bf16x8*)(Kt + swz_off(16 * m + r16, 4 * s + kq));
#pragma unroll
    for (int m = 0; m < 4; ++m)
#pragma unroll
        for (int r = 0; r < 4; ++r) bs[m][r] = bp[(16 * m + r) * 8];
    asm volatile("" ::: "memory");
    f32x4 S[4];
#pragma unroll
    for (int m = 0; m < 4; ++m) { S[m] = __builtin_amdgcn_mfma_f32_16x16x32_bf16(kf[m][0], Qf[0], (f32x4){0.f, 0.f, 0.f, 0.f}, 0, 0, 0); S[m] = __builtin_amdgcn_mfma_f32_16x16x32_bf16(kf[m][1], Qf[1], S[m], 0, 0, 0); }
#pragma unroll
    for (int md = 0; md < 4; ++md)
#pragma unroll
        for (int s = 0; s < 2; ++s) vf[md][s] = *(const LAS bf16x8*)(Vt + swz_off(16 * md + r16, 4 * s + kq));
    asm volatile("" ::: "memory");
    float mx4[4];
#pragma unroll
    for (int m = 0; m < 4; ++m) { S[m] = S[m] + bs[m];
        mx4[m] = fmaxf(fmaxf(S[m][0], S[m][1]), fmaxf(S[m][2], S[m][3])); }
    float mx = fmaxf(fmaxf(mx4[0], mx4[1]), fmaxf(mx4[2], mx4[3]));
    if (COLSEL && !colsel) mx = NEG_INF;
    if (__any(mx > mrun + LAZY_THR)) {
        mx = xmax_16_32(mx);
        const float mnew = fmaxf(mrun, mx), msafe = (mnew == NEG_INF) ? 0.f : mnew;
        const float alpha = fexp2(mrun - msafe);
        lrun *= alpha; mrun = mnew;
#pragma unroll
        for (int md = 0; md < 4; ++md) O[md] = O[md] * alpha;
    }
    const float mref = (COLSEL && !colsel) ? __builtin_inff() : ((mrun == NEG_INF) ? 0.f : mrun);
    float ps4[4];
#pragma unroll
    for (int m = 0; m < 4; ++m) {
#pragma unroll
        for (int r = 0; r < 4; ++r) S[m][r] = fexp2(S[m][r] - mref);
        ps4[m] = (S[m][0] + S[m][1]) + (S[m][2] + S[m][3]); }
    lrun += (ps4[0] + ps4[1]) + (ps4[2] + ps4[3]);
    bf16x8 Pf[2];
#pragma unroll
    for (int s = 0; s < 2; ++s) { const u32x4 w = (u32x4){pk_bf16(S[2 * s][0], S[2 * s][1]), pk_bf16(S[2 * s][2], S[2 * s][3]), pk_bf16(S[2 * s + 1][0], S[2 * s + 1][1]), pk_bf16(S[2 * s + 1][2], S[2 * s + 1][3])};
        Pf[s] = __builtin_bit_cast(bf16x8, w); }
#pragma unroll
    for (int md = 0; md < 4; ++md) { O[md] = __builtin_amdgcn_mfma_f32_16x16x32_bf16(vf[md][0], Pf[0], O[md], 0, 0, 0); O[md] = __builtin_amdgcn_mfma_f32_16x16x32_bf16(vf[md][1], Pf[1], O[md], 0, 0, 0); }
}

template <int DMAX>
__device__ __forceinline__ void quad_tile(f32x4 (&O)[4][4], float (&mrun)[4], float (&lrun)[4], LAS const bf16x8* QL, LAS const unsigned char* Kt, LAS const unsigned char* Vt,
                                          LAS const float* XT, int r16, int kq, int dbase0, int hh) {
    bf16x8 Pf[4][2];
    bf16x8 kf[4][2], vf[4][2];
    LAS const float* bp3 = XT + (4 * kq - dbase0 - 6 + DMAX) * 8 + (hh & 7);
#pragma unroll
    for (int m = 0; m < 4; ++m)
#pragma unroll
        for (int s = 0; s < 2; ++s) kf[m][s] = *(const LAS bf16x8*)(Kt + swz_off(16 * m + r16, 4 * s + kq));
    f32x4 bs[2][4]; bf16x8 qn[2][2];
#pragma unroll
    for (int m = 0; m < 4; ++m)
#pragma unroll
        for (int r = 0; r < 4; ++r) bs[0][m][r] = bp3[(16 * m + r + 6) * 8];
    qn[0][0] = QL[0]; qn[0][1] = QL[64];
    asm volatile("" ::: "memory");
#pragma unroll
    for (int p = 0; p < 4; ++p) {
        if (p < 3) {
#pragma unroll
            for (int m = 0; m < 4; ++m)
#pragma unroll
                for (int r = 0; r < 4; ++r) bs[(p + 1) & 1][m][r] = bp3[(16 * m + r + 6 - 2 * (p + 1)) * 8];
            qn[(p + 1) & 1][0] = QL[((p + 1) * 2) * 64]; qn[(p + 1) & 1][1] = QL[((p + 1) * 2 + 1) * 64];
        }
        asm volatile("" ::: "memory");
        f32x4 S[4];
#pragma unroll
        for (int m = 0; m < 4; ++m) { S[m] = __builtin_amdgcn_mfma_f32_16x16x32_bf16(kf[m][0], qn[p & 1][0], (f32x4){0.f, 0.f, 0.f, 0.f}, 0, 0, 0); S[m] = __builtin_amdgcn_mfma_f32_16x16x32_bf16(kf[m][1], qn[p & 1][1], S[m], 0, 0, 0); }
        float mx4[4];
#pragma unroll
        for (int m = 0; m < 4; ++m) { S[m] = S[m] + bs[p & 1][m]; mx4[m] = fmaxf(fmaxf(S[m][0], S[m][1]), fmaxf(S[m][2], S[m][3])); }
        float mx = fmaxf(fmaxf(mx4[0], mx4[1]), fmaxf(mx4[2], mx4[3]));
        if (__any(mx > mrun[p] + LAZY_THR)) {
            mx = xmax_16_32(mx);
            const float mnew = fmaxf(mrun[p], mx), msafe = (mnew == NEG_INF) ? 0.f : mnew;
            const float alpha = fexp2(mrun[p] - msafe);
            lrun[p] *= alpha; mrun[p] = mnew;
#pragma unroll
            for (int md = 0; md < 4; ++md) O[p][md] = O[p][md] * alpha;
        }
        const float mref = (mrun[p] == NEG_INF) ? 0.f : mrun[p];
        float ps4[4];
#pragma unroll
        for (int m = 0; m < 4; ++m) {
#pragma unroll
            for (int r = 0; r < 4; ++r) S[m][r] = fexp2(S[m][r] - mref);
            ps4[m] = (S[m][0] + S[m][1]) + (S[m][2] + S[m][3]); }
        lrun[p] += (ps4[0] + ps4[1]) + (ps4[2] + ps4[3]);
#pragma unroll
        for (int s = 0; s < 2; ++s) { const u32x4 w = (u32x4){pk_bf16(S[2 * s][0], S[2 * s][1]), pk_bf16(S[2 * s][2], S[2 * s][3]), pk_bf16(S[2 * s + 1][0], S[2 * s + 1][1]), pk_bf16(S[2 * s + 1][2], S[2 * s + 1][3])};
            Pf[p][s] = __builtin_bit_cast(bf16x8, w); }
    }
#pragma unroll
    for (int md = 0; md < 4; ++md)
#pragma unroll
        for (int s = 0; s < 2; ++s) vf[md][s] = *(const LAS bf16x8*)(Vt + swz_off(16 * md + r16, 4 * s + kq));
#pragma unroll
    for (int p = 0; p < 4; ++p)
#pragma unroll
        for (int md = 0; md < 4; ++md) { O[p][md] = __builtin_amdgcn_mfma_f32_16x16x32_bf16(vf[md][0], Pf[p][0], O[p][md], 0, 0, 0); O[p][md] = __builtin_amdgcn_mfma_f32_16x16x32_bf16(vf[md][1], Pf[p][1], O[p][md], 0, 0, 0); }
}

constexpr int AT_RING = 0;
constexpr int AT_KCMP = 65536;
constexpr int AT_VCMP = 81920;
constexpr int AT_SCORE = 98304;
constexpr int AT_XT = 131072;
constexpr int WIN_XT = 65536;
constexpr int WIN_QL = 65536 + 20480;
constexpr int SEL_DMAX = 255, SEL_NE = 319, WIN_DMAX = 575, WIN_NE = 639;
static_assert(AT_XT + SEL_NE * 32 <= LDS_CTL && WIN_XT + WIN_NE * 32 <= WIN_QL && WIN_QL + 65536 <= LDS_CTL, "attention LDS map");

__device__ __forceinline__ void win_unit(const Args& a, Frame& F, int b, int g, int qb) {
    LAS unsigned char* L = F.lds; const int lane = F.lane, w = F.wave, r16 = lane & 15, kq = lane >> 4, slot = r16 >> 3, h = r16 & 7, hh = g * 8 + h;
    const bf16_t* Kbg = (const bf16_t*)(a.ws + WS_KW) + (size_t)b * SEQ * 128 + g * 64;
    const bf16_t* Vtbg = (const bf16_t*)(a.ws + WS_VWT) + (size_t)(b * 2 + g) * 128 * 4096;
    const bf16_t* Qb = (const bf16_t*)(a.ws + WS_Q);
    LAS const float* XT = (LAS const float*)(L + WIN_XT);
    const int j0 = qb >= 8 ? qb - 8 : 0;
#pragma nounroll
    for (int t = 0; t < 3; ++t) if (j0 + t <= qb) tile_dma(Kbg, Vtbg, j0 + t, L + AT_RING + t * STB, w, lane);
    build_xt(a, F, WIN_XT, WIN_DMAX, WIN_NE, 512, g);
    LAS bf16x8* QL = (LAS bf16x8*)(L + WIN_QL + w * 8192) + lane;
#pragma unroll
    for (int p = 0; p < 4; ++p) { const int q = qb * 64 + w * 8 + 2 * p + slot; const bf16_t* qp = Qb + ((size_t)(b * SEQ + q)) * DM + g * 512 + h * 64 + 8 * kq;
        QL[(p * 2) * 64] = *(const bf16x8*)qp; QL[(p * 2 + 1) * 64] = *(const bf16x8*)(qp + 32); }
    f32x4 O[4][4]; float mr[4], lr[4];
#pragma unroll
    for (int p = 0; p < 4; ++p) { mr[p] = NEG_INF; lr[p] = 0.f;
#pragma unroll
        for (int md = 0; md < 4; ++md) O[p][md] = (f32x4){0.f, 0.f, 0.f, 0.f}; }
    asm volatile("s_waitcnt vmcnt(0) lgkmcnt(0)" ::: "memory");
    for (int j = j0; j <= qb; ++j) {
        tile_wait((qb - j) < 2 ? (qb - j) : 2);
        asm volatile("s_waitcnt lgkmcnt(0)" ::: "memory"); __builtin_amdgcn_s_barrier(); asm volatile("" ::: "memory");
        if (j + 3 <= qb) tile_dma(Kbg, Vtbg, j + 3, L + AT_RING + ((j - j0 + 3) % NST) * STB, w, lane);
        LAS const unsigned char* Kt = L + AT_RING + ((j - j0) % NST) * STB; LAS const unsigned char* Vt = Kt + 8192;
        quad_tile<WIN_DMAX>(O, mr, lr, QL, Kt, Vt, XT, r16, kq, 64 * (qb - j) + w * 8 + slot, hh);
    }
    bf16_t* OW = (bf16_t*)(a.ws + WS_OWIN);
#pragma unroll
    for (int p = 0; p < 4; ++p) { const float lt = xsum_16_32(lr[p]); const float inv = lt > 0.f ? 1.f / lt : 0.f;
        const int q = qb * 64 + w * 8 + 2 * p + slot; bf16_t* d = OW + ((size_t)(b * SEQ + q)) * DM + g * 512 + h * 64 + 4 * kq;
#pragma unroll
        for (int md = 0; md < 4; ++md) { const f32x4 o = O[p][md] * inv; *(u32x2*)(d + 16 * md) = (u32x2){pk_bf16(o.x, o.y), pk_bf16(o.z, o.w)}; } }
    __syncthreads();
}

template <int NE, int NQ> __device__ __forceinline__ void topk16(const unsigned (&key)[NQ][NE], unsigned long long (&sel)[NQ][NE], int lane) {
    unsigned T[NQ];
#pragma unroll
    for (int q = 0; q < NQ; ++q) T[q] = 0u;
    for (int bit = 31; bit >= 0; --bit) {
#pragma unroll
        for (int q = 0; q < NQ; ++q) { const unsigned cand = T[q] | (1u << bit); int cnt = 0;
#pragma unroll
            for (int e = 0; e < NE; ++e) cnt += __popcll(__ballot(key[q][e] >= cand));
            if (cnt >= 16) T[q] = cand; } }
    const unsigned long long lt = (1ull << lane) - 1ull;
#pragma unroll
    for (int q = 0; q < NQ; ++q) {
        if (T[q] == 0u) {
#pragma unroll
            for (int e = 0; e < NE; ++e) sel[q][e] = __ballot(key[q][e] > 0u);
        } else {
            int ngt = 0;
#pragma unroll
            for (int e = 0; e < NE; ++e) ngt += __popcll(__ballot(key[q][e] > T[q]));
            const int need = 16 - ngt; int prior = 0;
#pragma unroll
            for (int e = 0; e < NE; ++e) { const bool eq = key[q][e] == T[q]; const unsigned long long em = __ballot(eq); const int rank = prior + __popcll(em & lt);
                sel[q][e] = __ballot(key[q][e] > T[q] || (eq && rank < need)); prior += __popcll(em); }
        }
    }
}

__device__ __forceinline__ void nsa_unit(const Args& a, Frame& F, int b, int g, int qb) {
    LAS unsigned char* L = F.lds; const int tid = F.tid, lane = F.lane, w = F.wave, r16 = lane & 15, kq = lane >> 4, slot = r16 >> 3, h = r16 & 7, hh = g * 8 + h;
    const bf16_t* Kbg = (const bf16_t*)(a.ws + WS_KSL) + (size_t)b * SEQ * 128 + g * 64;
    const bf16_t* Vtbg = (const bf16_t*)(a.ws + WS_VSLT) + (size_t)(b * 2 + g) * 128 * 4096;
    const bf16_t* Qb = (const bf16_t*)(a.ws + WS_Q);
    LAS const float* XT = (LAS const float*)(L + AT_XT);
    LAS float* SCORE = (LAS float*)(L + AT_SCORE);
#pragma nounroll
    for (int t = 0; t < 3; ++t) if (t <= qb) tile_dma(Kbg, Vtbg, t, L + AT_RING + t * STB, w, lane);
    { const u32x4* ks = (const u32x4*)((const bf16_t*)(a.ws + WS_KCMPP) + (size_t)(b * 2 + g) * 128 * 64);
      const u32x4* vs = (const u32x4*)((const bf16_t*)(a.ws + WS_VCMPT) + (size_t)(b * 2 + g) * 64 * 128);
#pragma unroll
      for (int i = 0; i < 2; ++i) { const int c = tid + 512 * i;
          *(LAS u32x4*)(L + AT_KCMP + swz_off(c >> 3, c & 7)) = ks[c];
          const int row = c >> 4, ch = c & 15; *(LAS u32x4*)(L + AT_VCMP + row * 256 + (((ch & 8) | ((ch ^ row) & 7)) << 4)) = vs[c]; } }
    build_xt(a, F, AT_XT, SEL_DMAX, SEL_NE, 1 << 30, g);
    bf16x8 Qf[4][2];
#pragma unroll
    for (int p = 0; p < 4; ++p) { const int q = qb * 64 + w * 8 + 2 * p + slot; const bf16_t* qp = Qb + ((size_t)(b * SEQ + q)) * DM + g * 512 + h * 64 + 8 * kq;
        Qf[p][0] = *(const bf16x8*)qp; Qf[p][1] = *(const bf16x8*)(qp + 32); }
    __syncthreads();
    const float* Gt = (const float*)(a.ws + WS_G);
    bf16_t* A2 = (bf16_t*)(a.ws + WS_A2);
    const int nmt = (qb + 16) >> 4;
#pragma unroll
    for (int p = 0; p < 4; ++p) {
        const int i = w * 8 + 2 * p + slot, q = qb * 64 + i;
        f32x4 S[8]; float mx = NEG_INF;
#pragma unroll
        for (int m = 0; m < 8; ++m) { S[m] = (f32x4){NEG_INF, NEG_INF, NEG_INF, NEG_INF};
            if (m < nmt) { f32x4 c = (f32x4){0.f, 0.f, 0.f, 0.f};
#pragma unroll
                for (int s = 0; s < 2; ++s) { const bf16x8 kf = *(const LAS bf16x8*)(L + AT_KCMP + swz_off(16 * m + r16, 4 * s + kq)); c = __builtin_amdgcn_mfma_f32_16x16x32_bf16(kf, Qf[p][s], c, 0, 0, 0); }
#pragma unroll
                for (int r = 0; r < 4; ++r) { const int jb = 16 * m + 4 * kq + r; const bool vis = (jb < qb) || (jb == qb && i == 63);
                    int d = 64 * (qb - jb) + i - 63; d = d < 0 ? 0 : (d > 128 ? 128 : d);
                    const float v = vis ? c[r] + XT[(SEL_DMAX - d) * 8 + h] : NEG_INF; S[m][r] = v; mx = fmaxf(mx, v); } } }
        mx = xmax_16_32(mx);
        const float msafe = (mx == NEG_INF) ? 0.f : mx; float ps = 0.f;
#pragma unroll
        for (int m = 0; m < 8; ++m)
#pragma unroll
            for (int r = 0; r < 4; ++r) { const float pp = fexp2(S[m][r] - msafe); S[m][r] = pp; ps += pp; }
        ps = xsum_16_32(ps);
        const float inv = ps > 0.f ? 1.f / ps : 0.f;
#pragma unroll
        for (int m = 0; m < 8; ++m) { f32x4 pn = S[m] * inv; S[m] = pn;
            f32x4 im = pn;
#pragma unroll
            for (int r = 0; r < 4; ++r) im[r] = dpp_sum8(im[r]);
#pragma unroll
            for (int r = 0; r < 4; ++r) { const int jb = 16 * m + 4 * kq + r; const bool vis = (jb < qb) || (jb == qb && i == 63);
                im[r] = vis ? im[r] : (jb <= qb ? 2.0f : -1.0f); }
            if (h == 0) *(LAS f32x4*)(SCORE + i * 128 + 16 * m + 4 * kq) = im; }
        f32x4 oc[4];
#pragma unroll
        for (int md = 0; md < 4; ++md) oc[md] = (f32x4){0.f, 0.f, 0.f, 0.f};
#pragma unroll
        for (int s = 0; s < 4; ++s) if (2 * s < nmt) {
            const u32x4 wv = (u32x4){pk_bf16(S[2 * s][0], S[2 * s][1]), pk_bf16(S[2 * s][2], S[2 * s][3]), pk_bf16(S[2 * s + 1][0], S[2 * s + 1][1]), pk_bf16(S[2 * s + 1][2], S[2 * s + 1][3])};
            const bf16x8 pf = __builtin_bit_cast(bf16x8, wv);
#pragma unroll
            for (int md = 0; md < 4; ++md) { const int row = 16 * md + r16, ch = 4 * s + kq;
                const bf16x8 vf = *(const LAS bf16x8*)(L + AT_VCMP + row * 256 + (((ch & 8) | ((ch ^ row) & 7)) << 4));
                oc[md] = __builtin_amdgcn_mfma_f32_16x16x32_bf16(vf, pf, oc[md], 0, 0, 0); } }
        const float g0 = Gt[(size_t)(b * SEQ + q) * 48 + hh];
#pragma unroll
        for (int md = 0; md < 4; ++md) { const f32x4 o = oc[md] * g0;
            *(u32x2*)(A2 + (size_t)(b * SEQ + q) * DMIX + g * 512 + h * 64 + 4 * kq + 16 * md) = (u32x2){pk_bf16(o.x, o.y), pk_bf16(o.z, o.w)}; }
    }
    LDS_WAIT(); __builtin_amdgcn_wave_barrier(); asm volatile("" ::: "memory");
    unsigned long long mA[8], mB[8];
#pragma unroll
    for (int qh = 0; qh < 2; ++qh) { unsigned key[4][2]; unsigned long long sel[4][2];
#pragma unroll
        for (int qq = 0; qq < 4; ++qq) { const int i = w * 8 + 4 * qh + qq; const float sa = SCORE[i * 128 + lane], sb = SCORE[i * 128 + 64 + lane];
            key[qq][0] = sa >= 0.f ? __float_as_uint(sa) + 1u : 0u; key[qq][1] = sb >= 0.f ? __float_as_uint(sb) + 1u : 0u; }
        topk16<2, 4>(key, sel, lane);
#pragma unroll
        for (int qq = 0; qq < 4; ++qq) { mA[4 * qh + qq] = sel[qq][0]; mB[4 * qh + qq] = sel[qq][1]; } }
    __syncthreads();
    LAS bf16x8* QL = (LAS bf16x8*)(L + AT_KCMP + w * 8192) + lane;
#pragma unroll
    for (int p = 0; p < 4; ++p) { QL[(p * 2) * 64] = Qf[p][0]; QL[(p * 2 + 1) * 64] = Qf[p][1]; }
    LDS_WAIT(); asm volatile("" ::: "memory");
    f32x4 O[4][4]; float mr[4], lr[4];
#pragma unroll
    for (int p = 0; p < 4; ++p) { mr[p] = NEG_INF; lr[p] = 0.f;
#pragma unroll
        for (int md = 0; md < 4; ++md) O[p][md] = (f32x4){0.f, 0.f, 0.f, 0.f}; }
    asm volatile("s_waitcnt vmcnt(0)" ::: "memory");
    for (int j = 0; j <= qb; ++j) {
        if (j >= 3) tile_wait((qb - j) < 2 ? (qb - j) : 2);
        asm volatile("s_waitcnt lgkmcnt(0)" ::: "memory"); __builtin_amdgcn_s_barrier(); asm volatile("" ::: "memory");
        if (j + 3 <= qb) tile_dma(Kbg, Vtbg, j + 3, L + AT_RING + ((j + 3) % NST) * STB, w, lane);
        LAS const unsigned char* Kt = L + AT_RING + (j % NST) * STB; LAS const unsigned char* Vt = Kt + 8192;
#pragma unroll
        for (int p = 0; p < 4; ++p) {
            const bool a0 = (((j < 64 ? mA[2 * p] : mB[2 * p]) >> (j & 63)) & 1ull) != 0ull, a1 = (((j < 64 ? mA[2 * p + 1] : mB[2 * p + 1]) >> (j & 63)) & 1ull) != 0ull;
            if (a0 || a1) { const int i = w * 8 + 2 * p + slot; bf16x8 qf[2]; qf[0] = QL[(p * 2) * 64]; qf[1] = QL[(p * 2 + 1) * 64];
                pair_tile<SEL_DMAX, true>(O[p], mr[p], lr[p], qf, Kt, Vt, XT, r16, kq, slot ? a1 : a0, 64 * (qb - j) + i, hh); } }
    }
    const bf16_t* OW = (const bf16_t*)(a.ws + WS_OWIN); const bf16_t* SZ = (const bf16_t*)(a.ws + WS_SZA);
#pragma unroll
    for (int p = 0; p < 4; ++p) { const float lt = xsum_16_32(lr[p]);
        const int q = qb * 64 + w * 8 + 2 * p + slot; const size_t row = (size_t)(b * SEQ + q);
        const float g1 = Gt[row * 48 + 16 + hh], g2 = Gt[row * 48 + 32 + hh]; const float inv = lt > 0.f ? g1 / lt : 0.f;
        const int col = g * 512 + h * 64 + 4 * kq;
#pragma unroll
        for (int md = 0; md < 4; ++md) { const u32x2 ow = *(const u32x2*)(OW + row * DM + col + 16 * md), sz = *(const u32x2*)(SZ + row * DM + col + 16 * md);
            const u32x2 ocv = __builtin_nontemporal_load((const u32x2*)(A2 + row * DMIX + col + 16 * md));
            const f32x4 o = (f32x4){bflo(ocv.x), bfhi(ocv.x), bflo(ocv.y), bfhi(ocv.y)} + O[p][md] * inv + (f32x4){bflo(ow.x), bfhi(ow.x), bflo(ow.y), bfhi(ow.y)} * g2;
            const f32x4 r = o * (f32x4){bflo(sz.x), bfhi(sz.x), bflo(sz.y), bfhi(sz.y)};
            *(u32x2*)(A2 + row * DMIX + col + 16 * md) = (u32x2){pk_bf16(r.x, r.y), pk_bf16(r.z, r.w)}; }
        asm volatile("" ::: "memory"); }
    __syncthreads();
}

constexpr int SU_KT = 0, SU_VT = 17408, SU_QS = 34816, SU_PW = 36864, SU_IMP = 38912, SU_BT = 47360, SU_SEL = 55616, SU_SCORE = 55808;
struct VSrc { const float* k; const float* v; bool ok; };
__device__ __forceinline__ float valu_tile(LAS const float* KT, LAS const float* VT, LAS const float* QSh, LAS float* PWh, int lane, bool ok, float bias, float& m, float& l, float& O) {
    float s = 0.f;
#pragma unroll 4
    for (int d4 = 0; d4 < 16; ++d4) { const f32x4 kk = *(const LAS f32x4*)(KT + lane * 68 + 4 * d4), qq = *(const LAS f32x4*)(QSh + 4 * d4); s += kk.x * qq.x + kk.y * qq.y + kk.z * qq.z + kk.w * qq.w; }
    s = ok ? s + bias : NEG_INF;
    const float mt = wave_max(s), mnew = fmaxf(m, mt), msafe = (mnew == NEG_INF) ? 0.f : mnew;
    const float alpha = fexp2(m - msafe), p = fexp2(s - msafe);
    l = l * alpha + wave_sum(p); m = mnew;
    PWh[lane] = p; LDS_WAIT(); __builtin_amdgcn_wave_barrier();
    float o = O * alpha;
#pragma unroll 4
    for (int k4 = 0; k4 < 16; ++k4) { const f32x4 pp = *(const LAS f32x4*)(PWh + 4 * k4);
        o += pp.x * VT[(4 * k4) * 68 + lane] + pp.y * VT[(4 * k4 + 1) * 68 + lane] + pp.z * VT[(4 * k4 + 2) * 68 + lane] + pp.w * VT[(4 * k4 + 3) * 68 + lane]; }
    O = o; LDS_WAIT(); __builtin_amdgcn_wave_barrier();
    return s;
}
struct VRegs { f32x4 k0, k1, v0, v1; };
__device__ __forceinline__ void vfetch(VRegs& r, const VSrc& s) {
    if (s.ok) { const f32x4* kp = (const f32x4*)s.k; const f32x4* vp = (const f32x4*)s.v; r.k0 = kp[0]; r.k1 = kp[1]; r.v0 = vp[0]; r.v1 = vp[1]; }
    else { r.k0 = r.k1 = r.v0 = r.v1 = (f32x4){0.f, 0.f, 0.f, 0.f}; }
}
__device__ __forceinline__ void vstore(const VRegs& r, LAS unsigned char* L, int tid) {
    LAS float* kd = (LAS float*)(L + SU_KT) + (tid >> 3) * 68 + (tid & 7) * 8; LAS float* vd = (LAS float*)(L + SU_VT) + (tid >> 3) * 68 + (tid & 7) * 8;
    *(LAS f32x4*)kd = r.k0; *(LAS f32x4*)(kd + 4) = r.k1; *(LAS f32x4*)vd = r.v0; *(LAS f32x4*)(vd + 4) = r.v1;
}
__device__ __forceinline__ void load_bt(const Args& a, Frame& F, int off) {
    const float* BT = (const float*)(a.ws + WS_BT); LAS float* d = (LAS float*)(F.lds + off);
    for (int i = F.tid; i < 129 * 16; i += 512) d[i] = BT[i];
}
__device__ __forceinline__ void sample_unit(const Args& a, Frame& F, int sb, int g, int t) {
    LAS unsigned char* L = F.lds; const int tid = F.tid, lane = F.lane, h = F.wave, hh = g * 8 + h, key = tid >> 3, c8 = tid & 7;
    const int qpos = PAST + t; const size_t row = (size_t)NPR + sb * 4 + t;
    LAS float* QSh = (LAS float*)(L + SU_QS) + h * 64; LAS float* PWh = (LAS float*)(L + SU_PW) + h * 64; LAS float* IMP = (LAS float*)(L + SU_IMP);
    LAS const float* BTl = (LAS const float*)(L + SU_BT); LAS int* SEL = (LAS int*)(L + SU_SEL); LAS float* SCORE = (LAS float*)(L + SU_SCORE);
    LAS const float* KT = (LAS const float*)(L + SU_KT); LAS const float* VT = (LAS const float*)(L + SU_VT);
    load_bt(a, F, SU_BT);
    QSh[lane] = bf2f(((const bf16_t*)(a.ws + WS_Q))[row * DM + g * 512 + h * 64 + lane]);
    VRegs vr; VSrc src;
    const float* kc = (const float*)(a.ws + WS_KCMPS) + (size_t)(sb * 2 + g) * 256 * 64; const float* vc = (const float*)(a.ws + WS_VCMPS) + (size_t)(sb * 2 + g) * 256 * 64;
    float mc = NEG_INF, lc = 0.f, oc = 0.f, sc[4];
    src.k = kc + (size_t)key * 64 + c8 * 8; src.v = vc + (size_t)key * 64 + c8 * 8; src.ok = true; vfetch(vr, src);
    __syncthreads();
#pragma unroll
    for (int tl = 0; tl < 4; ++tl) {
        vstore(vr, L, tid); __syncthreads();
        if (tl < 3) { src.k = kc + (size_t)(64 * (tl + 1) + key) * 64 + c8 * 8; src.v = vc + (size_t)(64 * (tl + 1) + key) * 64 + c8 * 8; vfetch(vr, src); }
        int d = qpos - (64 * (64 * tl + lane) + 63); d = d > 128 ? 128 : d;
        sc[tl] = valu_tile(KT, VT, QSh, PWh, lane, true, BTl[d * 16 + hh], mc, lc, oc);
        __syncthreads();
    }
    { const float inv = 1.f / lc;
#pragma unroll
      for (int tl = 0; tl < 4; ++tl) IMP[h * 264 + 64 * tl + lane] = fexp2(sc[tl] - mc) * inv;
      oc *= inv; }
    __syncthreads();
    if (tid < 256) { float s = 0.f;
#pragma unroll
        for (int hq = 0; hq < 8; ++hq) s += IMP[hq * 264 + tid]; SCORE[tid] = s; }
    if (tid == 256) SCORE[256] = 2.0f;
    __syncthreads();
    if (h == 0) {
        unsigned keyv[1][5];
#pragma unroll
        for (int e = 0; e < 4; ++e) { const float s = SCORE[64 * e + lane]; keyv[0][e] = s >= 0.f ? __float_as_uint(s) + 1u : 0u; }
        keyv[0][4] = (lane == 0) ? __float_as_uint(SCORE[256]) + 1u : 0u;
        unsigned long long sel[1][5]; topk16<5, 1>(keyv, sel, lane);
        int base = 0;
#pragma unroll
        for (int e = 0; e < 5; ++e) { const bool on = (sel[0][e] >> lane) & 1ull; const int pos = base + __popcll(sel[0][e] & ((1ull << lane) - 1ull)); if (on && pos < 16) SEL[pos] = 64 * e + lane; base += __popcll(sel[0][e]); }
        if (lane == 0) SEL[16] = base < 16 ? base : 16;
    }
    __syncthreads();
    const int nsel = SEL[16];
    float ms = NEG_INF, ls = 0.f, os = 0.f;
    auto sel_src = [&](int n) { const int idx = SEL[n]; VSrc s;
        if (idx < 256) { const int page = a.page_table[sb * 128 + (idx >> 1)]; const size_t off = (((size_t)page * 128 + (idx & 1) * 64 + key) * 2 + g) * 64 + c8 * 8; s.k = a.cache_k_slc + off; s.v = a.cache_v_slc + off; s.ok = true; }
        else { const size_t off = ((size_t)(sb * 4 + (key & 3)) * 2 + g) * 64 + c8 * 8; s.k = a.out + O_SKC + 2 * SZ_SKV + off; s.v = a.out + O_SKC + 3 * SZ_SKV + off; s.ok = key < 4; }
        return s; };
    if (nsel > 0) { src = sel_src(0); vfetch(vr, src); }
    for (int n = 0; n < nsel; ++n) {
        vstore(vr, L, tid); __syncthreads();
        const int idx = SEL[n];
        if (n + 1 < nsel) { src = sel_src(n + 1); vfetch(vr, src); }
        int d = qpos - (64 * idx + lane); const bool ok = d >= 0; d = d < 0 ? 0 : (d > 128 ? 128 : d);
        (void)valu_tile(KT, VT, QSh, PWh, lane, ok, BTl[d * 16 + hh], ms, ls, os);
        __syncthreads();
    }
    float mw = NEG_INF, lw = 0.f, ow = 0.f;
    auto win_src = [&](int n) { VSrc s;
        if (n < 8) { const size_t off = (((size_t)sb * 512 + 64 * n + key) * 2 + g) * 64 + c8 * 8; s.k = a.cache_k_win + off; s.v = a.cache_v_win + off; s.ok = true; }
        else { const size_t off = (((size_t)sb * 512 + 508 + (key & 3)) * 2 + g) * 64 + c8 * 8; s.k = a.out + O_SKW + off; s.v = a.out + O_SKW + SZ_SW + off; s.ok = key < 4; }
        return s; };
    src = win_src(0); vfetch(vr, src);
    for (int n = 0; n < 9; ++n) {
        vstore(vr, L, tid); __syncthreads();
        if (n + 1 < 9) { src = win_src(n + 1); vfetch(vr, src); }
        int d; bool ok;
        if (n < 8) { const int r = 64 * n + lane; d = 512 + t - r; ok = r >= t; } else { d = t - lane; ok = lane <= t; }
        d = d < 0 ? 0 : (d > 128 ? 128 : d);
        (void)valu_tile(KT, VT, QSh, PWh, lane, ok, BTl[d * 16 + hh], mw, lw, ow);
        __syncthreads();
    }
    const float* Gt = (const float*)(a.ws + WS_G) + row * 48;
    const float o = Gt[hh] * oc + Gt[16 + hh] * (ls > 0.f ? os / ls : 0.f) + Gt[32 + hh] * (lw > 0.f ? ow / lw : 0.f);
    const int col = g * 512 + h * 64 + lane;
    const float sz = bf2f(((const bf16_t*)(a.ws + WS_SZA))[row * DM + col]);
    ((bf16_t*)(a.ws + WS_A2))[row * DMIX + col] = (bf16_t)(pk_bf16(o * sz, 0.f) & 0xffffu);
    __syncthreads();
}

constexpr int NPHASE = 7;
__global__ void __launch_bounds__(512, 2) fwd(Args a) {
    extern __shared__ __attribute__((aligned(16))) unsigned char lds_raw[];
    Frame F; F.lds = (LAS unsigned char*)lds_raw; F.tid = threadIdx.x; F.lane = F.tid & 63; F.wave = __builtin_amdgcn_readfirstlane(F.tid >> 6); F.G = gridDim.x; F.bid = blockIdx.x;
    for (int u = F.tid; u < (LDS_BYTES - LDS_CTL) / 4; u += 512) ((LAS unsigned*)(F.lds + LDS_CTL))[u] = 0u;
    __syncthreads();
    unsigned* ctl = (unsigned*)(a.ws + WS_CTL);
    XcdBarrier bar = xcd_barrier_post(ctl + 4096, (volatile LAS unsigned*)(F.lds + LDS_CTL));
    const int lo = a.ph_lo, hi = a.ph_hi;
#define IN(k) (lo <= (k) && (k) < hi)
#define SEAM(k) do { if (IN(k) && IN((k) + 1)) xcd_barrier(bar); } while (0)
    const int vcu = (F.G % 8 == 0) ? (F.bid % 8) * (F.G / 8) + F.bid / 8 : F.bid;
    if (IN(0)) { p0a(a, F); }
    SEAM(0);
    if (IN(1)) {
        p0b_rows(a, F);
        for (int u = F.bid; u < 256; u += F.G) compress_unit<0>(a, F, u >> 7, u & 127);
    }
    SEAM(1);
    if (IN(2)) {
        pg8::Gemm g{(const bf16_t*)(a.ws + WS_H), (const bf16_t*)(a.ws + WS_WINT), MROWS, NIN_PAD, DM};
        pg8::StaticOrder S; S.init(MROWS, NIN_PAD, F.G, F.bid);
        EpiIn E{a.out, a.ws};
        pg8::gemm_phase<EpiIn, pg8::StaticOrder, true, true>(F.lds, g, S, E);
    }
    SEAM(2);
    if (IN(3)) {
        for (int u = F.bid; u < 16; u += F.G) compress_unit<1>(a, F, u >> 3, u & 7);
        for (int u = vcu; u < 256; u += F.G) sample_unit(a, F, u >> 3, (u >> 2) & 1, u & 3);
        for (int u = vcu; u < 1024; u += F.G) { const int v = u & 255, k = u >> 8, s = v & 31; const int qb = k == 0 ? s : (k == 1 ? 63 - s : (k == 2 ? 64 + s : 127 - s));
            win_unit(a, F, v >> 6, (v >> 5) & 1, qb); }
        conv_rows(a, F); a2_zero_pad(a, F);
    }
    SEAM(3);
    if (IN(4)) {
        for (int u = vcu; u < 1024; u += F.G) { const int v = u & 255, k = u >> 8, s = v & 31; const int qb = k == 0 ? s : (k == 1 ? 63 - s : (k == 2 ? 64 + s : 127 - s));
            nsa_unit(a, F, v >> 6, (v >> 5) & 1, qb); }
    }
    SEAM(4);
    if (IN(5)) {
        pg8::Gemm g{(const bf16_t*)(a.ws + WS_A2), (const bf16_t*)(a.ws + WS_WOUTT), MROWS, DM, DMIX};
        pg8::StaticOrder S; S.init(MROWS, DM, F.G, F.bid);
        EpiOut E{a.out, a.ws, a.x_prompt, a.x_sample};
        pg8::gemm_phase<EpiOut, pg8::StaticOrder, true, true>(F.lds, g, S, E);
    }
    SEAM(5);
    if (IN(6)) { p5_rows(a, F); }
#undef IN
#undef SEAM
}

#ifndef MK_PER_PHASE
#define MK_PER_PHASE 0
#endif
extern "C" void kernel_launch(void* const* d_in, const int* in_sizes, int n_in, void* d_out, int out_size, void* d_ws, size_t ws_size, hipStream_t stream) {
    static int grid = 0;
    if (grid == 0) {
        if (n_in != 26 || (size_t)out_size != O_END || ws_size < WS_END) { fprintf(stderr, "kernel_launch: unexpected shapes: n_in %d out %d ws %zu\n", n_in, out_size, ws_size); grid = -1; return; }
        int dev = 0, cus = 0, per_cu = 0;
        if (hipGetDevice(&dev) != hipSuccess || hipDeviceGetAttribute(&cus, hipDeviceAttributeMultiprocessorCount, dev) != hipSuccess) { grid = -1; return; }
        if (hipFuncSetAttribute((const void*)fwd, hipFuncAttributeMaxDynamicSharedMemorySize, LDS_BYTES) != hipSuccess) { fprintf(stderr, "kernel_launch: hipFuncSetAttribute failed\n"); grid = -1; return; }
        if (hipOccupancyMaxActiveBlocksPerMultiprocessor(&per_cu, (const void*)fwd, 512, LDS_BYTES) != hipSuccess || per_cu < 1) { fprintf(stderr, "kernel_launch: occupancy query says %d\n", per_cu); }
        (void)hipGetLastError();
        grid = cus;
    }
    if (grid < 0) return;
    (void)hipMemsetAsync((char*)d_ws + WS_CTL, 0, CTL_ZERO_BYTES, stream);
    Args a{};
    a.x_prompt = (const float*)d_in[0]; a.x_sample = (const float*)d_in[1];
    a.cache_k_cmp = (const float*)d_in[2]; a.cache_v_cmp = (const float*)d_in[3]; a.cache_k_slc = (const float*)d_in[4]; a.cache_v_slc = (const float*)d_in[5];
    a.cache_k_win = (const float*)d_in[6]; a.cache_v_win = (const float*)d_in[7]; a.state_conv = (const float*)d_in[8]; a.page_table = (const int*)d_in[9];
    a.c_prompt = (const float*)d_in[10]; a.c_sample = (const float*)d_in[11]; a.ada_w = (const float*)d_in[12]; a.ada_b = (const float*)d_in[13]; a.norm_g = (const float*)d_in[14]; a.w_in = (const float*)d_in[15];
    a.cmp_pe_k = (const float*)d_in[16]; a.cmp_w1_k = (const float*)d_in[17]; a.cmp_w2_k = (const float*)d_in[18]; a.cmp_pe_v = (const float*)d_in[19]; a.cmp_w1_v = (const float*)d_in[20]; a.cmp_w2_v = (const float*)d_in[21];
    a.conv_w = (const float*)d_in[22]; a.w_out = (const float*)d_in[23]; a.rel_bias = (const float*)d_in[24]; a.final_g = (const float*)d_in[25];
    a.out = (float*)d_out; a.ws = (unsigned char*)d_ws;
#if MK_PER_PHASE
    for (int p = 0; p < NPHASE; ++p) { a.ph_lo = p; a.ph_hi = p + 1; hipLaunchKernelGGL(fwd, dim3(grid), dim3(512), LDS_BYTES, stream, a); }
#else
    a.ph_lo = 0; a.ph_hi = NPHASE;
    hipLaunchKernelGGL(fwd, dim3(grid), dim3(512), LDS_BYTES, stream, a);
#endif
#ifdef PROBE_REPEAT_PHASE
    a.ph_lo = PROBE_REPEAT_PHASE; a.ph_hi = PROBE_REPEAT_PHASE + 1;
    hipLaunchKernelGGL(fwd, dim3(grid), dim3(512), LDS_BYTES, stream, a);
#endif
    const hipError_t le = hipPeekAtLastError();
    if (le != hipSuccess) fprintf(stderr, "kernel_launch: launch failed: %s\n", hipGetErrorName(le));
}
```

Measured before the change: 2.026 ms.

## Split decode rows out of the big GEMMs and tile the conv along rows

The 128 decode rows are removed from both large GEMM phases, which now cover only the 32768 prompt rows (a multiple of the 256-row tile). The decode rows get small dedicated MFMA jobs: the in-projection is computed directly, and the out-projection is split along K into partials that the final norm pass sums. This removes the padded rows and the A2 zero-padding pass. The conv pass now walks 32 rows per thread, reusing previous rows and conv weights from registers instead of reloading them per row. The attention softmax also folds the bias into the MFMA accumulator and starts the running max at zero. Together these add extra code paths and a workspace buffer for the K-split partials.

```diff
diff --git a/kernel.hip b/kernel.hip
--- a/kernel.hip
+++ b/kernel.hip
@@ -59,7 +59,8 @@
 constexpr size_t WS_A2 = 439 * MiB;
 constexpr size_t WS_KC = 568 * MiB;
 constexpr size_t WS_VC = 576 * MiB, WS_KSL = 584 * MiB, WS_KW = 592 * MiB, WS_VSLT = 600 * MiB, WS_VWT = 608 * MiB;
-constexpr size_t WS_END = 616 * MiB;
+constexpr size_t WS_PART = 616 * MiB;
+constexpr size_t WS_END = 620 * MiB;
 
 constexpr int LDS_CTL = 153600;
 constexpr int LDS_BYTES = 153600 + 1024;
@@ -431,18 +432,8 @@
     }
 }
 
-struct EpiIn {
-    float* out; unsigned char* ws;
-    __device__ __forceinline__ void operator()(const f32x4 (&acc)[2][2][4][2], const pg8::Unit& u, int wr, int wc, int fr, int fq) const {
-        const int pn = u.pn, lc0 = wc * 32 + fq * 8;
-#pragma unroll
-        for (int ai = 0; ai < 2; ++ai)
-#pragma unroll
-            for (int m = 0; m < 4; ++m) {
-                const int row = u.pm * 256 + ai * 128 + wr * 64 + m * 16 + fr;
-                if (row >= NPR + NSR) continue;
-                const f32x4 a0 = acc[ai][0][m][0], a1 = acc[ai][0][m][1], b0 = acc[ai][1][m][0], b1 = acc[ai][1][m][1];
-                if (pn < 4) {
+__device__ __forceinline__ void emit_in_row(float* out, unsigned char* ws, int pn, int row, int lc0, const f32x4 a0, const f32x4 a1, const f32x4 b0, const f32x4 b1) {
+    if (pn < 4) {
                     bf16_t* d = (bf16_t*)(ws + WS_Q) + (size_t)row * DM + 256 * pn + lc0;
                     u32x4 w0, w1;
                     w0.x = pk_bf16(a0.x * QSCALE, a0.y * QSCALE); w0.y = pk_bf16(a0.z * QSCALE, a0.w * QSCALE); w0.z = pk_bf16(a1.x * QSCALE, a1.y * QSCALE); w0.w = pk_bf16(a1.z * QSCALE, a1.w * QSCALE);
@@ -500,89 +491,149 @@
                     w.z = pk_bf16(a1.x * siluf_(b1.x), a1.y * siluf_(b1.y)); w.w = pk_bf16(a1.z * siluf_(b1.z), a1.w * siluf_(b1.w));
                     *(u32x4*)((bf16_t*)(ws + WS_BCZ) + (size_t)row * DM + ch) = w;
                 }
+}
+struct EpiIn {
+    float* out; unsigned char* ws;
+    __device__ __forceinline__ void operator()(const f32x4 (&acc)[2][2][4][2], const pg8::Unit& u, int wr, int wc, int fr, int fq) const {
+        const int pn = u.pn, lc0 = wc * 32 + fq * 8;
+#pragma unroll
+        for (int ai = 0; ai < 2; ++ai)
+#pragma unroll
+            for (int m = 0; m < 4; ++m) {
+                const int row = u.pm * 256 + ai * 128 + wr * 64 + m * 16 + fr;
+                emit_in_row(out, ws, pn, row, lc0, acc[ai][0][m][0], acc[ai][0][m][1], acc[ai][1][m][0], acc[ai][1][m][1]);
             }
     }
 };
+__device__ __forceinline__ void sample_inproj_job(const Args& a, Frame& F, int job) {
+    const int pn = job >> 2, wc = job & 3, w = F.wave, lane = F.lane, fr = lane & 15, fq = lane >> 4;
+    const bf16_t* hp = (const bf16_t*)(a.ws + WS_H) + (size_t)(NPR + 16 * w + fr) * DM + 8 * fq;
+    const bf16_t* wp = (const bf16_t*)(a.ws + WS_WINT) + (size_t)(256 * pn + 32 * wc + fr) * DM + 8 * fq;
+    f32x4 acc[2][2];
+#pragma unroll
+    for (int i = 0; i < 2; ++i)
+#pragma unroll
+        for (int j = 0; j < 2; ++j) acc[i][j] = (f32x4){0.f, 0.f, 0.f, 0.f};
+#pragma unroll 8
+    for (int s = 0; s < 32; ++s) {
+        const bf16x8 hf = *(const bf16x8*)(hp + 32 * s);
+#pragma unroll
+        for (int bj = 0; bj < 2; ++bj)
+#pragma unroll
+            for (int n = 0; n < 2; ++n) { const bf16x8 wf = *(const bf16x8*)(wp + (size_t)(128 * bj + 16 * n) * DM + 32 * s); acc[bj][n] = __builtin_amdgcn_mfma_f32_16x16x32_bf16(wf, hf, acc[bj][n], 0, 0, 0); }
+    }
+    emit_in_row(a.out, a.ws, pn, NPR + 16 * w + fr, wc * 32 + fq * 8, acc[0][0], acc[0][1], acc[1][0], acc[1][1]);
+}
 
 struct EpiOut {
-    float* out; unsigned char* ws; const float* x_prompt; const float* x_sample;
+    float* out; unsigned char* ws; const float* x_prompt;
     __device__ __forceinline__ void operator()(const f32x4 (&acc)[2][2][4][2], const pg8::Unit& u, int wr, int wc, int fr, int fq) const {
         const int pn = u.pn, lc0 = wc * 32 + fq * 8; const float* MOD = (const float*)(ws + WS_MOD); float* RSQ = (float*)(ws + WS_RSQ);
 #pragma unroll
         for (int ai = 0; ai < 2; ++ai)
 #pragma unroll
             for (int m = 0; m < 4; ++m) {
-                const int row = u.pm * 256 + ai * 128 + wr * 64 + m * 16 + fr;
-                const bool valid = row < NPR + NSR; float ss = 0.f;
-                if (valid) {
-                    const float* xr; float* yr; int mr;
-                    if (row < NPR) { xr = x_prompt + (size_t)row * DM; yr = out + O_YP + (size_t)row * DM; mr = row >> 13; }
-                    else { xr = x_sample + (size_t)(row - NPR) * DM; yr = out + O_YS + (size_t)(row - NPR) * DM; mr = 4 + ((row - NPR) >> 2); }
-                    const float* gate = MOD + (size_t)mr * 3072 + 2048;
-#pragma unroll
-                    for (int bj = 0; bj < 2; ++bj)
-#pragma unroll
-                        for (int n = 0; n < 2; ++n) { const int c = 256 * pn + 128 * bj + lc0 + 4 * n;
-                            const f32x4 o = *(const f32x4*)(xr + c) + *(const f32x4*)(gate + c) * acc[ai][bj][m][n];
-                            ss += (o.x * o.x + o.y * o.y) + (o.z * o.z + o.w * o.w);
-                            *(f32x4*)(yr + c) = o; }
-                }
+                const int row = u.pm * 256 + ai * 128 + wr * 64 + m * 16 + fr; float ss = 0.f;
+                const float* xr = x_prompt + (size_t)row * DM; float* yr = out + O_YP + (size_t)row * DM;
+                const float* gate = MOD + (size_t)(row >> 13) * 3072 + 2048;
+#pragma unroll
+                for (int bj = 0; bj < 2; ++bj)
+#pragma unroll
+                    for (int n = 0; n < 2; ++n) { const int c = 256 * pn + 128 * bj + lc0 + 4 * n;
+                        const f32x4 o = *(const f32x4*)(xr + c) + *(const f32x4*)(gate + c) * acc[ai][bj][m][n];
+                        ss += (o.x * o.x + o.y * o.y) + (o.z * o.z + o.w * o.w);
+                        *(f32x4*)(yr + c) = o; }
                 ss += __shfl_xor(ss, 16); ss += __shfl_xor(ss, 32);
-                if (valid && fq == 0) RSQ[(size_t)row * 16 + pn * 4 + wc] = ss;
+                if (fq == 0) RSQ[(size_t)row * 16 + pn * 4 + wc] = ss;
             }
     }
 };
+__device__ __forceinline__ void sample_outproj_job(const Args& a, Frame& F, int job) {
+    const int kq4 = job >> 4, pn = (job >> 2) & 3, wc = job & 3, w = F.wave, lane = F.lane, fr = lane & 15, fq = lane >> 4;
+    const bf16_t* ap = (const bf16_t*)(a.ws + WS_A2) + (size_t)(NPR + 16 * w + fr) * DMIX + kq4 * 512 + 8 * fq;
+    const bf16_t* wp = (const bf16_t*)(a.ws + WS_WOUTT) + (size_t)(256 * pn + 32 * wc + fr) * DMIX + kq4 * 512 + 8 * fq;
+    f32x4 acc[2][2];
+#pragma unroll
+    for (int i = 0; i < 2; ++i)
+#pragma unroll
+        for (int j = 0; j < 2; ++j) acc[i][j] = (f32x4){0.f, 0.f, 0.f, 0.f};
+#pragma unroll 8
+    for (int s = 0; s < 16; ++s) {
+        const bf16x8 af = *(const bf16x8*)(ap + 32 * s);
+#pragma unroll
+        for (int bj = 0; bj < 2; ++bj)
+#pragma unroll
+            for (int n = 0; n < 2; ++n) { const bf16x8 wf = *(const bf16x8*)(wp + (size_t)(128 * bj + 16 * n) * DMIX + 32 * s); acc[bj][n] = __builtin_amdgcn_mfma_f32_16x16x32_bf16(wf, af, acc[bj][n], 0, 0, 0); }
+    }
+    float* P = (float*)(a.ws + WS_PART) + ((size_t)kq4 * NSR + 16 * w + fr) * DM + 256 * pn + wc * 32 + fq * 8;
+#pragma unroll
+    for (int bj = 0; bj < 2; ++bj)
+#pragma unroll
+        for (int n = 0; n < 2; ++n) *(f32x4*)(P + 128 * bj + 4 * n) = acc[bj][n];
+}
 
 __device__ __forceinline__ void p5_rows(const Args& a, Frame& F) {
-    const float* RSQ = (const float*)(a.ws + WS_RSQ);
+    const float* RSQ = (const float*)(a.ws + WS_RSQ); const float* MOD = (const float*)(a.ws + WS_MOD); const float* PART = (const float*)(a.ws + WS_PART);
     const int gw = F.bid * 8 + F.wave, NGW = F.G * 8;
     for (int row = gw; row < NPR + NSR; row += NGW) {
-        float s = (F.lane < 16) ? RSQ[(size_t)row * 16 + F.lane] : 0.f;
-        s = wave_sum(s);
-        const float rstd = 1.f / sqrtf(s * (1.f / DM) + EPS);
-        f32x4* y4 = (f32x4*)(row < NPR ? a.out + O_YP + (size_t)row * DM : a.out + O_YS + (size_t)(row - NPR) * DM) + F.lane;
-#pragma unroll
-        for (int j = 0; j < 4; ++j) { const f32x4 g = *((const f32x4*)a.final_g + F.lane + 64 * j); y4[64 * j] = y4[64 * j] * rstd * g; }
-    }
-}
-
+        if (row < NPR) {
+            float s = (F.lane < 16) ? RSQ[(size_t)row * 16 + F.lane] : 0.f;
+            s = wave_sum(s);
+            const float rstd = 1.f / sqrtf(s * (1.f / DM) + EPS);
+            f32x4* y4 = (f32x4*)(a.out + O_YP + (size_t)row * DM) + F.lane;
+#pragma unroll
+            for (int j = 0; j < 4; ++j) { const f32x4 g = *((const f32x4*)a.final_g + F.lane + 64 * j); y4[64 * j] = y4[64 * j] * rstd * g; }
+        } else {
+            const int sr = row - NPR; f32x4 o[4]; float s = 0.f;
+#pragma unroll
+            for (int j = 0; j < 4; ++j) { const int c = 4 * F.lane + 256 * j;
+                f32x4 acc = *(const f32x4*)(PART + (size_t)sr * DM + c);
+#pragma unroll
+                for (int k = 1; k < 4; ++k) acc = acc + *(const f32x4*)(PART + ((size_t)k * NSR + sr) * DM + c);
+                o[j] = *(const f32x4*)(a.x_sample + (size_t)sr * DM + c) + *(const f32x4*)(MOD + (size_t)(4 + (sr >> 2)) * 3072 + 2048 + c) * acc;
+                s += (o[j].x * o[j].x + o[j].y * o[j].y) + (o[j].z * o[j].z + o[j].w * o[j].w); }
+            const float rstd = 1.f / sqrtf(wave_sum(s) * (1.f / DM) + EPS);
+            f32x4* y4 = (f32x4*)(a.out + O_YS + (size_t)sr * DM) + F.lane;
+#pragma unroll
+            for (int j = 0; j < 4; ++j) { const f32x4 g = *((const f32x4*)a.final_g + F.lane + 64 * j); y4[64 * j] = o[j] * rstd * g; }
+        }
+    }
+}
+
+__device__ __forceinline__ void unpack8(const u32x4 w, float (&f)[8]) { f[0] = bflo(w.x); f[1] = bfhi(w.x); f[2] = bflo(w.y); f[3] = bfhi(w.y); f[4] = bflo(w.z); f[5] = bfhi(w.z); f[6] = bflo(w.w); f[7] = bfhi(w.w); }
 __device__ __forceinline__ void conv_rows(const Args& a, Frame& F) {
     const bf16_t* U = (const bf16_t*)(a.ws + WS_U); const bf16_t* BCZ = (const bf16_t*)(a.ws + WS_BCZ); bf16_t* A2 = (bf16_t*)(a.ws + WS_A2);
-    const size_t total = (size_t)(NPR + NSR) * 128;
-    for (size_t i = (size_t)F.bid * 512 + F.tid; i < total; i += (size_t)F.G * 512) {
-        const int row = (int)(i >> 7), c = (int)(i & 127) * 8;
-        float um2[8], um1[8], u0[8], bz[8];
-        { const u32x4 w = *(const u32x4*)(U + (size_t)row * DM + c); u0[0] = bflo(w.x); u0[1] = bfhi(w.x); u0[2] = bflo(w.y); u0[3] = bfhi(w.y); u0[4] = bflo(w.z); u0[5] = bfhi(w.z); u0[6] = bflo(w.w); u0[7] = bfhi(w.w); }
-        { const u32x4 w = *(const u32x4*)(BCZ + (size_t)row * DM + c); bz[0] = bflo(w.x); bz[1] = bfhi(w.x); bz[2] = bflo(w.y); bz[3] = bfhi(w.y); bz[4] = bflo(w.z); bz[5] = bfhi(w.z); bz[6] = bflo(w.w); bz[7] = bfhi(w.w); }
-        int t; const float* st = nullptr;
-        if (row < NPR) t = row & (SEQ - 1); else { t = (row - NPR) & 3; st = a.state_conv + (size_t)((row - NPR) >> 2) * 2 * 1024 + c; }
-        if (t >= 1) { const u32x4 w = *(const u32x4*)(U + (size_t)(row - 1) * DM + c); um1[0] = bflo(w.x); um1[1] = bfhi(w.x); um1[2] = bflo(w.y); um1[3] = bfhi(w.y); um1[4] = bflo(w.z); um1[5] = bfhi(w.z); um1[6] = bflo(w.w); um1[7] = bfhi(w.w); }
-        else if (st) {
+    constexpr int CH = 32; const int nitem = (NPR / CH) * 128;
+    for (int it = F.bid * 512 + F.tid; it < nitem; it += F.G * 512) {
+        const int c = (it & 127) * 8, r0 = (it >> 7) * CH;
+        float w0[8], w1[8], w2[8], um2[8], um1[8];
+#pragma unroll
+        for (int j = 0; j < 8; ++j) { w0[j] = a.conv_w[c + j]; w1[j] = a.conv_w[1024 + c + j]; w2[j] = a.conv_w[2048 + c + j]; um2[j] = 0.f; um1[j] = 0.f; }
+        if ((r0 & (SEQ - 1)) != 0) { unpack8(*(const u32x4*)(U + (size_t)(r0 - 2) * DM + c), um2); unpack8(*(const u32x4*)(U + (size_t)(r0 - 1) * DM + c), um1); }
+#pragma unroll 4
+        for (int r = r0; r < r0 + CH; ++r) {
+            float u0[8], bz[8], o[8];
+            unpack8(*(const u32x4*)(U + (size_t)r * DM + c), u0); unpack8(*(const u32x4*)(BCZ + (size_t)r * DM + c), bz);
+#pragma unroll
+            for (int j = 0; j < 8; ++j) { o[j] = (w0[j] * um2[j] + w1[j] * um1[j] + w2[j] * u0[j]) * bz[j]; um2[j] = um1[j]; um1[j] = u0[j]; }
+            *(u32x4*)(A2 + (size_t)r * DMIX + 1024 + c) = (u32x4){pk_bf16(o[0], o[1]), pk_bf16(o[2], o[3]), pk_bf16(o[4], o[5]), pk_bf16(o[6], o[7])};
+        }
+    }
+    for (int it = F.bid * 512 + F.tid; it < NSR * 128; it += F.G * 512) {
+        const int sr = it >> 7, c = (it & 127) * 8, row = NPR + sr, t = sr & 3; const float* st = a.state_conv + (size_t)(sr >> 2) * 2 * 1024 + c;
+        float u0[8], bz[8], um1[8], um2[8], o[8];
+        unpack8(*(const u32x4*)(U + (size_t)row * DM + c), u0); unpack8(*(const u32x4*)(BCZ + (size_t)row * DM + c), bz);
+        if (t >= 1) unpack8(*(const u32x4*)(U + (size_t)(row - 1) * DM + c), um1); else {
 #pragma unroll
             for (int j = 0; j < 8; ++j) um1[j] = st[1024 + j]; }
-        else {
-#pragma unroll
-            for (int j = 0; j < 8; ++j) um1[j] = 0.f; }
-        if (t >= 2) { const u32x4 w = *(const u32x4*)(U + (size_t)(row - 2) * DM + c); um2[0] = bflo(w.x); um2[1] = bfhi(w.x); um2[2] = bflo(w.y); um2[3] = bfhi(w.y); um2[4] = bflo(w.z); um2[5] = bfhi(w.z); um2[6] = bflo(w.w); um2[7] = bfhi(w.w); }
-        else if (st) {
+        if (t >= 2) unpack8(*(const u32x4*)(U + (size_t)(row - 2) * DM + c), um2); else {
 #pragma unroll
             for (int j = 0; j < 8; ++j) um2[j] = st[(t == 1 ? 1024 : 0) + j]; }
-        else {
-#pragma unroll
-            for (int j = 0; j < 8; ++j) um2[j] = 0.f; }
-        float r[8];
-#pragma unroll
-        for (int j = 0; j < 8; ++j) r[j] = (a.conv_w[c + j] * um2[j] + a.conv_w[1024 + c + j] * um1[j] + a.conv_w[2048 + c + j] * u0[j]) * bz[j];
-        u32x4 o; o.x = pk_bf16(r[0], r[1]); o.y = pk_bf16(r[2], r[3]); o.z = pk_bf16(r[4], r[5]); o.w = pk_bf16(r[6], r[7]);
-        *(u32x4*)(A2 + (size_t)row * DMIX + 1024 + c) = o;
-    }
-}
-__device__ __forceinline__ void a2_zero_pad(const Args& a, Frame& F) {
-    bf16_t* A2 = (bf16_t*)(a.ws + WS_A2) + (size_t)(NPR + NSR) * DMIX;
-    const size_t total = (size_t)(MROWS - NPR - NSR) * DMIX / 8;
-    for (size_t i = (size_t)F.bid * 512 + F.tid; i < total; i += (size_t)F.G * 512) *(u32x4*)(A2 + i * 8) = (u32x4){0u, 0u, 0u, 0u};
-}
-
+#pragma unroll
+        for (int j = 0; j < 8; ++j) o[j] = (a.conv_w[c + j] * um2[j] + a.conv_w[1024 + c + j] * um1[j] + a.conv_w[2048 + c + j] * u0[j]) * bz[j];
+        *(u32x4*)(A2 + (size_t)row * DMIX + 1024 + c) = (u32x4){pk_bf16(o[0], o[1]), pk_bf16(o[2], o[3]), pk_bf16(o[4], o[5]), pk_bf16(o[6], o[7])};
+    }
+}
 template <int MODE> __device__ __forceinline__ void compress_unit(const Args& a, Frame& F, int kv, int tl) {
     LAS unsigned char* L = F.lds;
     constexpr int PITCH = 72, STG = 128 * PITCH * 2;
@@ -703,7 +754,7 @@
     asm volatile("" ::: "memory");
     f32x4 S[4];
 #pragma unroll
-    for (int m = 0; m < 4; ++m) { S[m] = __builtin_amdgcn_mfma_f32_16x16x32_bf16(kf[m][0], Qf[0], (f32x4){0.f, 0.f, 0.f, 0.f}, 0, 0, 0); S[m] = __builtin_amdgcn_mfma_f32_16x16x32_bf16(kf[m][1], Qf[1], S[m], 0, 0, 0); }
+    for (int m = 0; m < 4; ++m) { S[m] = __builtin_amdgcn_mfma_f32_16x16x32_bf16(kf[m][0], Qf[0], bs[m], 0, 0, 0); S[m] = __builtin_amdgcn_mfma_f32_16x16x32_bf16(kf[m][1], Qf[1], S[m], 0, 0, 0); }
 #pragma unroll
     for (int md = 0; md < 4; ++md)
 #pragma unroll
@@ -711,24 +762,27 @@
     asm volatile("" ::: "memory");
     float mx4[4];
 #pragma unroll
-    for (int m = 0; m < 4; ++m) { S[m] = S[m] + bs[m];
-        mx4[m] = fmaxf(fmaxf(S[m][0], S[m][1]), fmaxf(S[m][2], S[m][3])); }
+    for (int m = 0; m < 4; ++m) mx4[m] = fmaxf(fmaxf(S[m][0], S[m][1]), fmaxf(S[m][2], S[m][3]));
     float mx = fmaxf(fmaxf(mx4[0], mx4[1]), fmaxf(mx4[2], mx4[3]));
     if (COLSEL && !colsel) mx = NEG_INF;
-    if (__any(mx > mrun + LAZY_THR)) {
+    if (__any(mx > mrun + LAZY_THR || (lrun == 0.f && mx < mrun - LAZY_THR && mx != NEG_INF))) {
         mx = xmax_16_32(mx);
-        const float mnew = fmaxf(mrun, mx), msafe = (mnew == NEG_INF) ? 0.f : mnew;
-        const float alpha = fexp2(mrun - msafe);
+        const bool first = xmax_16_32(lrun) == 0.f;
+        const float mnew = first ? ((mx == NEG_INF) ? mrun : mx) : fmaxf(mrun, mx);
+        const float alpha = first ? 1.f : fexp2(mrun - mnew);
         lrun *= alpha; mrun = mnew;
 #pragma unroll
         for (int md = 0; md < 4; ++md) O[md] = O[md] * alpha;
     }
-    const float mref = (COLSEL && !colsel) ? __builtin_inff() : ((mrun == NEG_INF) ? 0.f : mrun);
+    if (__any(mrun != 0.f)) {
+#pragma unroll
+        for (int m = 0; m < 4; ++m) S[m] = S[m] - mrun; }
     float ps4[4];
 #pragma unroll
     for (int m = 0; m < 4; ++m) {
 #pragma unroll
-        for (int r = 0; r < 4; ++r) S[m][r] = fexp2(S[m][r] - mref);
+        for (int r = 0; r < 4; ++r) S[m][r] = fexp2(S[m][r]);
+        if (COLSEL && !colsel) S[m] = (f32x4){0.f, 0.f, 0.f, 0.f};
         ps4[m] = (S[m][0] + S[m][1]) + (S[m][2] + S[m][3]); }
     lrun += (ps4[0] + ps4[1]) + (ps4[2] + ps4[3]);
     bf16x8 Pf[2];
@@ -768,25 +822,28 @@
         asm volatile("" ::: "memory");
         f32x4 S[4];
 #pragma unroll
-        for (int m = 0; m < 4; ++m) { S[m] = __builtin_amdgcn_mfma_f32_16x16x32_bf16(kf[m][0], qn[p & 1][0], (f32x4){0.f, 0.f, 0.f, 0.f}, 0, 0, 0); S[m] = __builtin_amdgcn_mfma_f32_16x16x32_bf16(kf[m][1], qn[p & 1][1], S[m], 0, 0, 0); }
+        for (int m = 0; m < 4; ++m) { S[m] = __builtin_amdgcn_mfma_f32_16x16x32_bf16(kf[m][0], qn[p & 1][0], bs[p & 1][m], 0, 0, 0); S[m] = __builtin_amdgcn_mfma_f32_16x16x32_bf16(kf[m][1], qn[p & 1][1], S[m], 0, 0, 0); }
         float mx4[4];
 #pragma unroll
-        for (int m = 0; m < 4; ++m) { S[m] = S[m] + bs[p & 1][m]; mx4[m] = fmaxf(fmaxf(S[m][0], S[m][1]), fmaxf(S[m][2], S[m][3])); }
+        for (int m = 0; m < 4; ++m) mx4[m] = fmaxf(fmaxf(S[m][0], S[m][1]), fmaxf(S[m][2], S[m][3]));
         float mx = fmaxf(fmaxf(mx4[0], mx4[1]), fmaxf(mx4[2], mx4[3]));
-        if (__any(mx > mrun[p] + LAZY_THR)) {
+        if (__any(mx > mrun[p] + LAZY_THR || (lrun[p] == 0.f && mx < mrun[p] - LAZY_THR && mx != NEG_INF))) {
             mx = xmax_16_32(mx);
-            const float mnew = fmaxf(mrun[p], mx), msafe = (mnew == NEG_INF) ? 0.f : mnew;
-            const float alpha = fexp2(mrun[p] - msafe);
+            const bool first = xmax_16_32(lrun[p]) == 0.f;
+            const float mnew = first ? ((mx == NEG_INF) ? mrun[p] : mx) : fmaxf(mrun[p], mx);
+            const float alpha = first ? 1.f : fexp2(mrun[p] - mnew);
             lrun[p] *= alpha; mrun[p] = mnew;
 #pragma unroll
             for (int md = 0; md < 4; ++md) O[p][md] = O[p][md] * alpha;
         }
-        const float mref = (mrun[p] == NEG_INF) ? 0.f : mrun[p];
+        if (__any(mrun[p] != 0.f)) {
+#pragma unroll
+            for (int m = 0; m < 4; ++m) S[m] = S[m] - mrun[p]; }
         float ps4[4];
 #pragma unroll
         for (int m = 0; m < 4; ++m) {
 #pragma unroll
-            for (int r = 0; r < 4; ++r) S[m][r] = fexp2(S[m][r] - mref);
+            for (int r = 0; r < 4; ++r) S[m][r] = fexp2(S[m][r]);
             ps4[m] = (S[m][0] + S[m][1]) + (S[m][2] + S[m][3]); }
         lrun[p] += (ps4[0] + ps4[1]) + (ps4[2] + ps4[3]);
 #pragma unroll
@@ -829,7 +886,7 @@
         QL[(p * 2) * 64] = *(const bf16x8*)qp; QL[(p * 2 + 1) * 64] = *(const bf16x8*)(qp + 32); }
     f32x4 O[4][4]; float mr[4], lr[4];
 #pragma unroll
-    for (int p = 0; p < 4; ++p) { mr[p] = NEG_INF; lr[p] = 0.f;
+    for (int p = 0; p < 4; ++p) { mr[p] = 0.f; lr[p] = 0.f;
 #pragma unroll
         for (int md = 0; md < 4; ++md) O[p][md] = (f32x4){0.f, 0.f, 0.f, 0.f}; }
     asm volatile("s_waitcnt vmcnt(0) lgkmcnt(0)" ::: "memory");
@@ -964,7 +1021,7 @@
     LDS_WAIT(); asm volatile("" ::: "memory");
     f32x4 O[4][4]; float mr[4], lr[4];
 #pragma unroll
-    for (int p = 0; p < 4; ++p) { mr[p] = NEG_INF; lr[p] = 0.f;
+    for (int p = 0; p < 4; ++p) { mr[p] = 0.f; lr[p] = 0.f;
 #pragma unroll
         for (int md = 0; md < 4; ++md) O[p][md] = (f32x4){0.f, 0.f, 0.f, 0.f}; }
     asm volatile("s_waitcnt vmcnt(0)" ::: "memory");
@@ -1127,8 +1184,9 @@
     }
     SEAM(1);
     if (IN(2)) {
-        pg8::Gemm g{(const bf16_t*)(a.ws + WS_H), (const bf16_t*)(a.ws + WS_WINT), MROWS, NIN_PAD, DM};
-        pg8::StaticOrder S; S.init(MROWS, NIN_PAD, F.G, F.bid);
+        for (int u = F.bid; u < 112; u += F.G) sample_inproj_job(a, F, u);
+        pg8::Gemm g{(const bf16_t*)(a.ws + WS_H), (const bf16_t*)(a.ws + WS_WINT), NPR, NIN_PAD, DM};
+        pg8::StaticOrder S; S.init(NPR, NIN_PAD, F.G, F.bid);
         EpiIn E{a.out, a.ws};
         pg8::gemm_phase<EpiIn, pg8::StaticOrder, true, true>(F.lds, g, S, E);
     }
@@ -1138,7 +1196,7 @@
         for (int u = vcu; u < 256; u += F.G) sample_unit(a, F, u >> 3, (u >> 2) & 1, u & 3);
         for (int u = vcu; u < 1024; u += F.G) { const int v = u & 255, k = u >> 8, s = v & 31; const int qb = k == 0 ? s : (k == 1 ? 63 - s : (k == 2 ? 64 + s : 127 - s));
             win_unit(a, F, v >> 6, (v >> 5) & 1, qb); }
-        conv_rows(a, F); a2_zero_pad(a, F);
+        conv_rows(a, F);
     }
     SEAM(3);
     if (IN(4)) {
@@ -1147,9 +1205,10 @@
     }
     SEAM(4);
     if (IN(5)) {
-        pg8::Gemm g{(const bf16_t*)(a.ws + WS_A2), (const bf16_t*)(a.ws + WS_WOUTT), MROWS, DM, DMIX};
-        pg8::StaticOrder S; S.init(MROWS, DM, F.G, F.bid);
-        EpiOut E{a.out, a.ws, a.x_prompt, a.x_sample};
+        for (int u = F.bid; u < 64; u += F.G) sample_outproj_job(a, F, u);
+        pg8::Gemm g{(const bf16_t*)(a.ws + WS_A2), (const bf16_t*)(a.ws + WS_WOUTT), NPR, DM, DMIX};
+        pg8::StaticOrder S; S.init(NPR, DM, F.G, F.bid);
+        EpiOut E{a.out, a.ws, a.x_prompt};
         pg8::gemm_phase<EpiOut, pg8::StaticOrder, true, true>(F.lds, g, S, E);
     }
     SEAM(5);
```

New measurement: 2.025 ms. No clear change (-0.0%).
